# Optimization experiments

Hardware: AMD Instinct MI355X
Metric: run time of the kernel (lower is better)

## Reference

```python
import math
import jax
import jax.numpy as jnp
from jax import lax
import numpy as np

D_MODEL = 2048
BATCH = 2
SEQ = 4096
DEPTH = 4

GRID_W = 64
CTX_LEN = 256
N_MIXERS = 3
EPS = 1e-6
ROPE_BASE = 10000.0
N_MOD = 6

DA_HEAD_DIM = 128
DA_HEADS = D_MODEL // (2 * DA_HEAD_DIM)
DA_WIDTH = 2 * DA_HEADS * DA_HEAD_DIM
DA_Q_BLOCK = 128

SG_CHUNK = 128
SG_GROUP_DIM = 128
SG_WIDTH = D_MODEL
SG_GROUPS = SG_WIDTH // SG_GROUP_DIM

RET_HEADS = D_MODEL // 256
RET_KEY_DIM = D_MODEL // RET_HEADS
RET_VAL_DIM = 2 * D_MODEL // RET_HEADS
RET_CHUNK = 128

FFN_HIDDEN = -((-8 * D_MODEL) // (3 * 256)) * 256


def rms_norm(x, gain=None):
    xf = x.astype(jnp.float32)
    y = (xf * lax.rsqrt(jnp.mean(xf * xf, axis=-1, keepdims=True) + EPS)).astype(x.dtype)
    return y if gain is None else y * gain


def modulate(h, shift, scale):
    return h * (1.0 + scale) + shift


def axial_rope_tables(n_tokens, head_dim, dtype):
    rows = n_tokens // GRID_W
    row = jnp.broadcast_to(jnp.arange(rows)[:, None], (rows, GRID_W)).reshape(-1).astype(jnp.float32)
    col = jnp.broadcast_to(jnp.arange(GRID_W)[None, :], (rows, GRID_W)).reshape(-1).astype(jnp.float32)
    n_freq = head_dim // 4
    inv_freq = ROPE_BASE ** (-jnp.arange(n_freq, dtype=jnp.float32) / n_freq)
    ang = jnp.concatenate([row[:, None] * inv_freq, col[:, None] * inv_freq], axis=-1)
    return jnp.cos(ang).astype(dtype), jnp.sin(ang).astype(dtype)


def apply_rope(x, cos, sin):
    shape = (x.shape[1],) + (1,) * (x.ndim - 3) + (cos.shape[-1],)
    cos = cos.reshape(shape)
    sin = sin.reshape(shape)
    x1, x2 = jnp.split(x, 2, axis=-1)
    return jnp.concatenate([x1 * cos - x2 * sin, x1 * sin + x2 * cos], axis=-1)


def swiglu(h, w_gate_up, w_down):
    a, g = jnp.split(h @ w_gate_up, 2, axis=-1)
    return (jax.nn.silu(a) * g) @ w_down


def diff_attn_core(q, k, v, lam, scale):
    s = jnp.einsum('bqhmd,bkhmd->bhmqk', q, k).astype(jnp.float32) * scale
    p = jax.nn.softmax(s, axis=-1)
    p_diff = p[:, :, 0] - lam * p[:, :, 1]
    return jnp.einsum('bhqk,bkhe->bqhe', p_diff.astype(v.dtype), v)


def diff_attention_mixer(hx, hc, w_qkv, w_o, lam_vecs, subln_g, lambda_init, cos, sin, need_ctx):
    def proj(h):
        b, n, _ = h.shape
        q, k, v = jnp.split(h @ w_qkv, 3, axis=-1)
        return (q.reshape(b, n, DA_HEADS, 2, DA_HEAD_DIM),
                k.reshape(b, n, DA_HEADS, 2, DA_HEAD_DIM),
                v.reshape(b, n, DA_HEADS, 2 * DA_HEAD_DIM))

    qx, kx, vx = proj(hx)
    qc, kc, vc = proj(hc)
    qx = apply_rope(qx, cos, sin)
    kx = apply_rope(kx, cos, sin)
    lv = lam_vecs.astype(jnp.float32)
    lam = jnp.exp(jnp.sum(lv[0] * lv[1])) - jnp.exp(jnp.sum(lv[2] * lv[3])) + lambda_init
    scale = DA_HEAD_DIM ** -0.5

    k_all = jnp.concatenate([kc, kx], axis=1)
    v_all = jnp.concatenate([vc, vx], axis=1)
    b, n = qx.shape[0], qx.shape[1]
    nb = n // DA_Q_BLOCK
    qb = qx.reshape(b, nb, DA_Q_BLOCK, DA_HEADS, 2, DA_HEAD_DIM).swapaxes(0, 1)
    ox = lax.map(lambda qq: diff_attn_core(qq, k_all, v_all, lam, scale), qb)
    ox = ox.swapaxes(0, 1).reshape(b, n, DA_HEADS, 2 * DA_HEAD_DIM)

    def finish(o):
        bb, nn = o.shape[0], o.shape[1]
        o = rms_norm(o, subln_g) * (1.0 - lambda_init)
        return o.reshape(bb, nn, DA_WIDTH) @ w_o

    yx = finish(ox)
    yc = finish(diff_attn_core(qc, kc, vc, lam, scale)) if need_ctx else None
    return yx, yc


def spatial_gating_mixer(h, w_in, v_gain, w_s, b_s, w_out):
    b, n, _ = h.shape
    z = jax.nn.gelu(h @ w_in, approximate=False)
    u, v = jnp.split(z, 2, axis=-1)
    v = rms_norm(v, v_gain)
    v = v.reshape(b, n // SG_CHUNK, SG_CHUNK, SG_GROUPS, SG_GROUP_DIM)
    v = jnp.einsum('gpq,bcqgd->bcpgd', w_s, v) + b_s.T[:, :, None]
    return (u * v.reshape(b, n, SG_WIDTH)) @ w_out


def retention_chunk_scan(q, k, v, log_gamma, state0):
    b, n, h, _ = q.shape
    dv = v.shape[-1]
    nc = n // RET_CHUNK

    def chunks(t):
        return t.reshape(b, nc, RET_CHUNK, h, t.shape[-1]).transpose(1, 0, 3, 2, 4)

    pos = jnp.arange(RET_CHUNK, dtype=jnp.float32)
    dist = pos[:, None] - pos[None, :]
    decay = jnp.where(dist >= 0, jnp.exp(log_gamma[:, None, None] * jnp.maximum(dist, 0.0)), 0.0)
    xi = jnp.exp(log_gamma[:, None] * (pos + 1.0))[..., None]
    zeta = jnp.exp(log_gamma[:, None] * (RET_CHUNK - 1.0 - pos))[..., None]
    g_chunk = jnp.exp(log_gamma * RET_CHUNK)[:, None, None]

    def step(s, qkv):
        qc, kc, vc = qkv
        scores = jnp.einsum('bhqd,bhkd->bhqk', qc, kc) * decay
        o = jnp.einsum('bhqk,bhke->bhqe', scores, vc) + jnp.einsum('bhqd,bhde->bhqe', qc, s) * xi
        s = g_chunk * s + jnp.einsum('bhkd,bhke->bhde', kc * zeta, vc)
        return s, o.astype(jnp.float32)

    s_final, o = lax.scan(step, state0, (chunks(q), chunks(k), chunks(v)))
    o = o.transpose(1, 0, 3, 2, 4).reshape(b, n, h, dv)
    return o, s_final


def retention_mixer(hx, hc, w_q, w_k, w_v, w_g, w_o, decay_param, cos, sin, need_ctx):
    log_gamma = -jnp.exp(decay_param.astype(jnp.float32))

    def proj(h):
        b, n, _ = h.shape
        q = (h @ w_q).reshape(b, n, RET_HEADS, RET_KEY_DIM)
        k = (h @ w_k).reshape(b, n, RET_HEADS, RET_KEY_DIM) * (RET_KEY_DIM ** -0.5)
        v = (h @ w_v).reshape(b, n, RET_HEADS, RET_VAL_DIM)
        return q, k, v

    qx, kx, vx = proj(hx)
    qx = apply_rope(qx, cos, sin)
    kx = apply_rope(kx, cos, sin)
    qc, kc, vc = proj(hc)
    s0 = jnp.zeros((hx.shape[0], RET_HEADS, RET_KEY_DIM, RET_VAL_DIM), jnp.float32)

    def flip(t):
        return jnp.flip(t, axis=1)

    oc_f, sc_f = retention_chunk_scan(qc, kc, vc, log_gamma[0], s0)
    oc_b, sc_b = retention_chunk_scan(flip(qc), flip(kc), flip(vc), log_gamma[1], s0)
    ox_f, _ = retention_chunk_scan(qx, kx, vx, log_gamma[0], sc_f)
    ox_b, _ = retention_chunk_scan(flip(qx), flip(kx), flip(vx), log_gamma[1], sc_b)

    def finish(o, h):
        b, n, _ = h.shape
        o = rms_norm(o).astype(h.dtype).reshape(b, n, RET_HEADS * RET_VAL_DIM)
        return (jax.nn.silu(h @ w_g) * o) @ w_o

    yx = finish(ox_f + flip(ox_b), hx)
    yc = finish(oc_f + flip(oc_b), hc) if need_ctx else None
    return yx, yc


def setup_inputs(seed: int = 0) -> dict:
    key = jax.random.key(seed)
    keys = iter(jax.random.split(key, 40))

    def nrm(shape, std=1.0):
        return jax.random.normal(next(keys), shape, jnp.float32) * std

    d = D_MODEL
    n_a, n_b, n_c = [len(range(kind, DEPTH, N_MIXERS)) for kind in range(N_MIXERS)]
    gamma = 1.0 - 2.0 ** (-5.0 - np.arange(RET_HEADS))
    decay0 = jnp.asarray(np.log(-np.log(gamma)), jnp.float32)
    ret_qk = RET_HEADS * RET_KEY_DIM
    ret_v = RET_HEADS * RET_VAL_DIM
    return {
        'x': nrm((BATCH, SEQ, d)),
        'c': nrm((BATCH, d)),
        'ctx': nrm((BATCH, CTX_LEN, d)),
        'c_ctx': nrm((d,)),
        'ada_w': nrm((DEPTH, d, N_MOD * d), 0.5 * d ** -0.5),
        'ada_b': nrm((DEPTH, N_MOD * d), 0.01),
        'norm_mix_g': 1.0 + nrm((DEPTH, d), 0.02),
        'norm_ffn_g': 1.0 + nrm((DEPTH, d), 0.02),
        'ffn_w_gate_up': nrm((DEPTH, d, 2 * FFN_HIDDEN), d ** -0.5),
        'ffn_w_down': nrm((DEPTH, FFN_HIDDEN, d), FFN_HIDDEN ** -0.5),
        'da_w_qkv': nrm((n_a, d, 3 * DA_WIDTH), d ** -0.5),
        'da_w_o': nrm((n_a, DA_WIDTH, d), DA_WIDTH ** -0.5),
        'da_lambda': nrm((n_a, 4, DA_HEAD_DIM), 0.1),
        'da_subln_g': 1.0 + nrm((n_a, 2 * DA_HEAD_DIM), 0.02),
        'sg_w_in': nrm((n_b, d, 2 * SG_WIDTH), d ** -0.5),
        'sg_v_g': 1.0 + nrm((n_b, SG_WIDTH), 0.02),
        'sg_w_s': nrm((n_b, SG_GROUPS, SG_CHUNK, SG_CHUNK), SG_CHUNK ** -0.5),
        'sg_b_s': 1.0 + nrm((n_b, SG_GROUPS, SG_CHUNK), 0.02),
        'sg_w_out': nrm((n_b, SG_WIDTH, d), SG_WIDTH ** -0.5),
        'ret_w_q': nrm((n_c, d, ret_qk), d ** -0.5),
        'ret_w_k': nrm((n_c, d, ret_qk), d ** -0.5),
        'ret_w_v': nrm((n_c, d, ret_v), d ** -0.5),
        'ret_w_g': nrm((n_c, d, ret_v), d ** -0.5),
        'ret_w_o': nrm((n_c, ret_v, d), ret_v ** -0.5),
        'ret_decay': decay0 + nrm((n_c, 2, RET_HEADS), 0.05),
        'final_norm_g': 1.0 + nrm((d,), 0.02),
    }


def reference(x, c, ctx, c_ctx, ada_w, ada_b, norm_mix_g, norm_ffn_g, ffn_w_gate_up, ffn_w_down,
              da_w_qkv, da_w_o, da_lambda, da_subln_g,
              sg_w_in, sg_v_g, sg_w_s, sg_b_s, sg_w_out,
              ret_w_q, ret_w_k, ret_w_v, ret_w_g, ret_w_o, ret_decay, final_norm_g):
    n_lat = x.shape[1]
    da_cos, da_sin = axial_rope_tables(n_lat, DA_HEAD_DIM, x.dtype)
    ret_cos, ret_sin = axial_rope_tables(n_lat, RET_KEY_DIM, x.dtype)
    silu_c = jax.nn.silu(c)
    silu_cc = jax.nn.silu(c_ctx)

    for i in range(DEPTH):
        last = i == DEPTH - 1
        kind = i % N_MIXERS
        j = i // N_MIXERS
        mod_x = (silu_c @ ada_w[i] + ada_b[i])[:, None, :]
        mod_c = silu_cc @ ada_w[i] + ada_b[i]
        sx1, cx1, gx1, sx2, cx2, gx2 = jnp.split(mod_x, N_MOD, axis=-1)
        sc1, cc1, gc1, sc2, cc2, gc2 = jnp.split(mod_c, N_MOD, axis=-1)

        hx = modulate(rms_norm(x, norm_mix_g[i]), sx1, cx1)
        hc = modulate(rms_norm(ctx, norm_mix_g[i]), sc1, cc1)
        if kind == 0:
            lambda_init = 0.8 - 0.6 * math.exp(-0.3 * i)
            yx, yc = diff_attention_mixer(hx, hc, da_w_qkv[j], da_w_o[j], da_lambda[j], da_subln_g[j],
                                          lambda_init, da_cos, da_sin, not last)
        elif kind == 1:
            yx = spatial_gating_mixer(hx, sg_w_in[j], sg_v_g[j], sg_w_s[j], sg_b_s[j], sg_w_out[j])
            yc = None if last else spatial_gating_mixer(hc, sg_w_in[j], sg_v_g[j], sg_w_s[j], sg_b_s[j], sg_w_out[j])
        else:
            yx, yc = retention_mixer(hx, hc, ret_w_q[j], ret_w_k[j], ret_w_v[j], ret_w_g[j], ret_w_o[j],
                                     ret_decay[j], ret_cos, ret_sin, not last)

        x = x + gx1 * yx
        x = x + gx2 * swiglu(modulate(rms_norm(x, norm_ffn_g[i]), sx2, cx2), ffn_w_gate_up[i], ffn_w_down[i])
        if not last:
            ctx = ctx + gc1 * yc
            ctx = ctx + gc2 * swiglu(modulate(rms_norm(ctx, norm_ffn_g[i]), sc2, cc2),
                                     ffn_w_gate_up[i], ffn_w_down[i])

    return rms_norm(x, final_norm_g)
```

## Files before the change

### kernel.hip

```cpp
#include <hip/hip_runtime.h>
#include <cstdio>
#include <cstdint>

constexpr int DM = 2048, NB = 2, SEQ = 4096, CTXL = 256, TB = SEQ + CTXL  , MALL = NB * TB  ;
constexpr int FFH = 5632, DEPTH = 4;
constexpr float EPSN = 1e-6f;

namespace pg8 {
#define PG8_LAS __attribute__((address_space(3)))
typedef unsigned short bf16_t;
typedef short bf16x8 __attribute__((ext_vector_type(8)));
typedef float f32x4 __attribute__((ext_vector_type(4)));
typedef unsigned u32x4 __attribute__((ext_vector_type(4)));
constexpr int BM = 256, BK = 64, HALF = 128, HTB = HALF * BK * 2  , STAGE_BYTES = 8 * HTB, NXCD = 8, WGM = 8;

__host__ __device__ __forceinline__ int lds_byte(int r, int c) { const int st = (r >> 4) * 2 + (c >> 5), rr = r & 15, cc = c & 31, ob = rr * 64 + cc * 2; return st * 1024 + (ob ^ (((ob >> 9) & 1) << 5)); }
__host__ __device__ __forceinline__ void stage_rc(int b, int& R, int& C) { const int st = b / 1024, sb = b % 1024, swz = sb ^ (((sb >> 9) & 1) << 5); R = (st >> 1) * 16 + swz / 64; C = (st & 1) * 32 + (swz % 64) / 2; }
__host__ __device__ __forceinline__ int perm32(int rho) { const int n = rho >> 4, i = rho & 15; return 8 * (i >> 2) + 4 * n + (i & 3); }

struct Unit { int pm, pn, k0, nt, slab; };
struct Gemm { const bf16_t* A; const bf16_t* Bt; int M, N, K; };


struct Order {
    int nM, nN, nwg, G, c, skip, ntk, S, snt;
    __device__ __forceinline__ void init(int nM_, int nN_, int G_, int c_, int skip_, int ntk_, int S_, int snt_) { nM = nM_; nN = nN_; nwg = nM * nN; G = G_; c = c_; skip = skip_; ntk = ntk_; S = S_; snt = snt_; }
    __device__ __forceinline__ bool next(int i, Unit& u) const {
        const long L = (long)i * G + c;
        if (L >= nwg) {
            const int s = (int)(L - nwg); if (s >= 2 * nN * S) return false;
            const int cu = s / S, part = s - cu * S; u.pm = (cu >= nN) ? 17 : 0; u.pn = (cu >= nN) ? cu - nN : cu; u.k0 = part * snt; u.nt = snt; u.slab = part; return true;
        }
        int wgid = (int)L; { const int q = nwg / NXCD, r = nwg % NXCD, xcd = wgid % NXCD, off = wgid / NXCD; wgid = (xcd < r ? xcd * (q + 1) : r * (q + 1) + (xcd - r) * q) + off; }
        const int nig = WGM * nN, gid = wgid / nig, fm = gid * WGM, gsz = (nM - fm) < WGM ? (nM - fm) : WGM;
        int pm = fm + ((wgid % nig) % gsz); u.pn = (wgid % nig) / gsz;
        if (skip) pm = pm + 1 + (pm >= 16 ? 1 : 0);
        u.pm = pm; u.k0 = 0; u.nt = ntk; u.slab = -1; return true;
    }
    __device__ __forceinline__ void a_ready(const Unit&) const {}
    __device__ __forceinline__ void done(const Unit&) const {}
};

typedef float f32x2_t __attribute__((ext_vector_type(2))); typedef __bf16 bf16x2_t __attribute__((ext_vector_type(2)));
__device__ __forceinline__ unsigned cvt_pk_bf16(float lo, float hi) { f32x2_t v = {lo, hi}; bf16x2_t b = __builtin_convertvector(v, bf16x2_t); return __builtin_bit_cast(unsigned, b); }
typedef float f32x2 __attribute__((ext_vector_type(2)));
__device__ __forceinline__ f32x2 gelu_pk(f32x2 v) {
    const f32x2 av = __builtin_elementwise_abs(v), d = av * 0.2316418882f + 1.0f;
    f32x2 t; t.x = __builtin_amdgcn_rcpf(d.x); t.y = __builtin_amdgcn_rcpf(d.y);
    f32x2 q = t * 0.5307027145f + (-0.7265760135f); q = q * t + 0.7107068705f; q = q * t + (-0.142248368f); q = q * t + 0.127414796f; q = q * t;
    const f32x2 s = (v * v) * (-0.72134752044f);
    f32x2 e; e.x = __builtin_amdgcn_exp2f(s.x); e.y = __builtin_amdgcn_exp2f(s.y);
    const f32x2 m = v * (q * e), r = v - m;
    f32x2 o; o.x = v.x < 0.f ? m.x : r.x; o.y = v.y < 0.f ? m.y : r.y; return o;
}
__device__ __forceinline__ f32x4 gelu4(f32x4 v) { const f32x2 a = gelu_pk((f32x2){v[0], v[1]}), b = gelu_pk((f32x2){v[2], v[3]}); return (f32x4){a.x, a.y, b.x, b.y}; }
__device__ __forceinline__ float silu1(float x) { return x * __builtin_amdgcn_rcpf(1.0f + __builtin_amdgcn_exp2f(-1.4426950408889634f * x)); }
__device__ __forceinline__ f32x4 silu4(f32x4 v) { return (f32x4){silu1(v[0]), silu1(v[1]), silu1(v[2]), silu1(v[3])}; }
__device__ __forceinline__ u32x4 pack8(f32x4 a, f32x4 b) { u32x4 w; w.x = cvt_pk_bf16(a[0], a[1]); w.y = cvt_pk_bf16(a[2], a[3]); w.z = cvt_pk_bf16(b[0], b[1]); w.w = cvt_pk_bf16(b[2], b[3]); return w; }
__device__ __forceinline__ int cvec_of_panel(int pm) { return (pm % 17 == 0) ? 2 : pm / 17; }

struct EpiRes {
    static constexpr bool PERM = false, AFTER_DRAIN = false;
    float* X; const float* modl; int gofs; float* SL; float pscale;
    __device__ __forceinline__ void operator()(const f32x4 (&acc)[2][2][4][2], const Unit& u, int wr, int wc, int fr, int fq) const {
        const int col0 = u.pn * BM + wc * 32 + 4 * fq;
        if (u.slab >= 0) {
            const int crow0 = (u.pm == 17 ? 256 : 0) + wr * 64 + fr; float* base = SL + ((size_t)u.slab * 512 + crow0) * DM + col0;
#pragma unroll
            for (int ai = 0; ai < 2; ++ai)
#pragma unroll
                for (int m = 0; m < 4; ++m) { float* rowp = base + (size_t)(ai * HALF + m * 16) * DM;
#pragma unroll
                    for (int bj = 0; bj < 2; ++bj)
#pragma unroll
                        for (int n = 0; n < 2; ++n) *(f32x4*)(rowp + bj * HALF + n * 16) = acc[ai][bj][m][n]; }
            return;
        }
        const float* gate = modl + cvec_of_panel(u.pm) * 12288 + gofs;
        const int row0 = u.pm * BM + wr * 64 + fr;
        f32x4 gv[2][2];
#pragma unroll
        for (int bj = 0; bj < 2; ++bj)
#pragma unroll
            for (int n = 0; n < 2; ++n) gv[bj][n] = *(const f32x4*)(gate + col0 + bj * HALF + n * 16) * pscale;
#pragma unroll
        for (int ai = 0; ai < 2; ++ai)
#pragma unroll
            for (int m = 0; m < 4; ++m) { float* rowp = X + (size_t)(row0 + ai * HALF + m * 16) * DM + col0;
#pragma unroll
                for (int bj = 0; bj < 2; ++bj)
#pragma unroll
                    for (int n = 0; n < 2; ++n) { f32x4* p = (f32x4*)(rowp + bj * HALF + n * 16); *p = *p + gv[bj][n] * acc[ai][bj][m][n]; } }
    }
};
struct EpiSwiglu {
    static constexpr bool PERM = true, AFTER_DRAIN = false;
    bf16_t* H;
    __device__ __forceinline__ void operator()(const f32x4 (&acc)[2][2][4][2], const Unit& u, int wr, int wc, int fr, int fq) const {
        const int row0 = u.pm * BM + wr * 64 + fr, col0 = u.pn * HALF + wc * 32 + 8 * fq;
#pragma unroll
        for (int ai = 0; ai < 2; ++ai)
#pragma unroll
            for (int m = 0; m < 4; ++m) { bf16_t* rowp = H + (size_t)(row0 + ai * HALF + m * 16) * FFH + col0;
                const f32x4 o0 = silu4(acc[ai][0][m][0]) * acc[ai][1][m][0], o1 = silu4(acc[ai][0][m][1]) * acc[ai][1][m][1];
                *(u32x4*)rowp = pack8(o0, o1); }
    }
};
struct EpiQkvDa {
    static constexpr bool PERM = true, AFTER_DRAIN = false;
    bf16_t *Q, *K, *V; const float *rc, *rs;
    __device__ __forceinline__ void operator()(const f32x4 (&acc)[2][2][4][2], const Unit& u, int wr, int wc, int fr, int fq) const {
        const int row0 = u.pm * BM + wr * 64 + fr;
        if (u.pn >= 16) {
            const int col0 = (u.pn - 16) * BM + wc * 32 + 8 * fq;
#pragma unroll
            for (int ai = 0; ai < 2; ++ai)
#pragma unroll
                for (int m = 0; m < 4; ++m) { bf16_t* rowp = V + (size_t)(row0 + ai * HALF + m * 16) * DM + col0;
#pragma unroll
                    for (int bj = 0; bj < 2; ++bj) *(u32x4*)(rowp + bj * HALF) = pack8(acc[ai][bj][m][0], acc[ai][bj][m][1]); }
        } else {
            bf16_t* dst = (u.pn < 8) ? Q : K; const int h = u.pn & 7;
            const bool lat = (u.pm % 17) != 0; const int tb = (u.pm / 17) * TB + CTXL;
            const int mp = wc >> 1, dd0 = (wc & 1) * 32 + 8 * fq, colb = h * 256 + mp * 128 + dd0;
#pragma unroll
            for (int ai = 0; ai < 2; ++ai)
#pragma unroll
                for (int m = 0; m < 4; ++m) { const int row = row0 + ai * HALF + m * 16;
                    f32x4 o1a = acc[ai][0][m][0], o1b = acc[ai][0][m][1], o2a = acc[ai][1][m][0], o2b = acc[ai][1][m][1];
                    if (lat) { const size_t to = (size_t)(row - tb) * 64 + dd0;
                        const f32x4 ca = *(const f32x4*)(rc + to), cb = *(const f32x4*)(rc + to + 4), sa = *(const f32x4*)(rs + to), sb = *(const f32x4*)(rs + to + 4);
                        const f32x4 x1a = o1a, x1b = o1b, x2a = o2a, x2b = o2b;
                        o1a = x1a * ca - x2a * sa; o2a = x1a * sa + x2a * ca; o1b = x1b * cb - x2b * sb; o2b = x1b * sb + x2b * cb; }
                    bf16_t* rowp = dst + (size_t)row * DM + colb;
                    *(u32x4*)rowp = pack8(o1a, o1b); *(u32x4*)(rowp + 64) = pack8(o2a, o2b); }
        }
    }
};
struct EpiSgIn {
    static constexpr bool PERM = true, AFTER_DRAIN = false;
    bf16_t *U, *V; float* VSS;
    __device__ __forceinline__ void operator()(const f32x4 (&acc)[2][2][4][2], const Unit& u, int wr, int wc, int fr, int fq) const {
        const int row0 = u.pm * BM + wr * 64 + fr; const bool isv = u.pn >= 8;
        bf16_t* dst = isv ? V : U; const int col0 = (u.pn & 7) * BM + wc * 32 + 8 * fq;
#pragma unroll
        for (int ai = 0; ai < 2; ++ai)
#pragma unroll
            for (int m = 0; m < 4; ++m) { const int row = row0 + ai * HALF + m * 16; bf16_t* rowp = dst + (size_t)row * DM + col0; float ss = 0.f;
#pragma unroll
                for (int bj = 0; bj < 2; ++bj) { const f32x4 v0 = gelu4(acc[ai][bj][m][0]), v1 = gelu4(acc[ai][bj][m][1]);
                    ss += (v0[0] * v0[0] + v0[1] * v0[1]) + (v0[2] * v0[2] + v0[3] * v0[3]) + (v1[0] * v1[0] + v1[1] * v1[1]) + (v1[2] * v1[2] + v1[3] * v1[3]);
                    *(u32x4*)(rowp + bj * HALF) = pack8(v0, v1); }
                if (isv) { ss += __shfl_xor(ss, 16); ss += __shfl_xor(ss, 32); if (fq == 0) VSS[(size_t)row * 32 + (u.pn - 8) * 4 + wc] = ss; } }
    }
};
struct EpiRet {
    static constexpr bool PERM = true, AFTER_DRAIN = false;
    bf16_t *Q, *K, *V, *Gt; const float *rc, *rs;
    __device__ __forceinline__ void operator()(const f32x4 (&acc)[2][2][4][2], const Unit& u, int wr, int wc, int fr, int fq) const {
        const int row0 = u.pm * BM + wr * 64 + fr;
        if (u.pn >= 16) {
            const bool isg = u.pn >= 32; bf16_t* dst = isg ? Gt : V; const int col0 = ((u.pn - 16) & 15) * BM + wc * 32 + 8 * fq;
#pragma unroll
            for (int ai = 0; ai < 2; ++ai)
#pragma unroll
                for (int m = 0; m < 4; ++m) { bf16_t* rowp = dst + (size_t)(row0 + ai * HALF + m * 16) * 4096 + col0;
#pragma unroll
                    for (int bj = 0; bj < 2; ++bj) { f32x4 v0 = acc[ai][bj][m][0], v1 = acc[ai][bj][m][1]; if (isg) { v0 = silu4(v0); v1 = silu4(v1); }
                        *(u32x4*)(rowp + bj * HALF) = pack8(v0, v1); } }
        } else {
            const bool isk = u.pn >= 8; bf16_t* dst = isk ? K : Q; const int h = u.pn & 7; const float sc = isk ? 0.0625f : 1.0f;
            const bool lat = (u.pm % 17) != 0; const int tb = (u.pm / 17) * TB + CTXL;
            const int p0 = wc * 32 + 8 * fq, colb = h * 256 + p0;
#pragma unroll
            for (int ai = 0; ai < 2; ++ai)
#pragma unroll
                for (int m = 0; m < 4; ++m) { const int row = row0 + ai * HALF + m * 16;
                    f32x4 o1a = acc[ai][0][m][0], o1b = acc[ai][0][m][1], o2a = acc[ai][1][m][0], o2b = acc[ai][1][m][1];
                    if (lat) { const size_t to = (size_t)(row - tb) * 128 + p0;
                        const f32x4 ca = *(const f32x4*)(rc + to), cb = *(const f32x4*)(rc + to + 4), sa = *(const f32x4*)(rs + to), sb = *(const f32x4*)(rs + to + 4);
                        const f32x4 x1a = o1a, x1b = o1b, x2a = o2a, x2b = o2b;
                        o1a = x1a * ca - x2a * sa; o2a = x1a * sa + x2a * ca; o1b = x1b * cb - x2b * sb; o2b = x1b * sb + x2b * cb; }
                    bf16_t* rowp = dst + (size_t)row * DM + colb;
                    *(u32x4*)rowp = pack8(o1a * sc, o1b * sc); *(u32x4*)(rowp + 128) = pack8(o2a * sc, o2b * sc); }
        }
    }
};

template <class Epi, class Sched, bool ALIGN_EPI = false, bool SP2 = false>
__device__ __forceinline__ void gemm_phase(const int tid, PG8_LAS unsigned char* lds, const Gemm g, const Sched& S, const Epi& E) {
    const int wid = __builtin_amdgcn_readfirstlane(tid >> 6), lane = tid & 63, wr = wid >> 2, wc = wid & 3, fr = lane & 15, fq = lane >> 4;
    const int K = g.K;
    unsigned voffA[2], voffB[2];
#pragma unroll
    for (int i = 0; i < 2; ++i) { int R, C; stage_rc(tid * 16 + i * 8192, R, C); const int Rb = Epi::PERM ? ((R & ~31) + perm32(R & 31)) : R;
        voffA[i] = (unsigned)(R * K + C) * 2u; voffB[i] = (unsigned)(Rb * K + C) * 2u; }
    const size_t kstep = (size_t)(BK * 2);
    const size_t hstep = (size_t)HALF * K * 2;
    const size_t tstep = 2 * hstep;
    const unsigned ldsw = (unsigned)wid * 1024u;
    const int aoff = lds_byte(wr * 64 + fr, fq * 8), boff = lds_byte(wc * 32 + fr, fq * 8);
#define PG8_SA(b, h) (((b) * 2 + (h)) * HTB)
#define PG8_SB(b, h) ((4 + (b) * 2 + (h)) * HTB)
#define PG8_STAGE(bufoff, gbase, voff) do { _Pragma("unroll") for (int _i = 0; _i < 2; ++_i) \
        __builtin_amdgcn_global_load_lds((const unsigned*)((const char*)(gbase) + (voff)[_i]), (PG8_LAS unsigned*)(lds + (bufoff) + ldsw + _i * 8192), 16, 0, 0); } while (0)
#define PG8_LDA(dst, b, h) do { _Pragma("unroll") for (int m = 0; m < 4; ++m) _Pragma("unroll") for (int k = 0; k < 2; ++k) dst[m][k] = *(const PG8_LAS bf16x8*)(lds + PG8_SA(b, h) + aoff + m * 2048 + k * 1024); } while (0)
#define PG8_LDB(dst, b, h) do { _Pragma("unroll") for (int n = 0; n < 2; ++n) _Pragma("unroll") for (int k = 0; k < 2; ++k) dst[n][k] = *(const PG8_LAS bf16x8*)(lds + PG8_SB(b, h) + boff + n * 2048 + k * 1024); } while (0)
#define PG8_MMA(ai, bj, At, Bt) do { __builtin_amdgcn_s_setprio(1); _Pragma("unroll") for (int m = 0; m < 4; ++m) _Pragma("unroll") for (int n = 0; n < 2; ++n) _Pragma("unroll") for (int k = 0; k < 2; ++k) \
        acc[ai][bj][m][n] = __builtin_amdgcn_mfma_f32_16x16x32_bf16(Bt[n][k], At[m][k], acc[ai][bj][m][n], 0, 0, 0); __builtin_amdgcn_s_setprio(0); } while (0)
#define PG8_WAIT_V(n) asm volatile("s_waitcnt vmcnt(" #n ")" ::: "memory")
#define PG8_WAIT_L(n) asm volatile("s_waitcnt lgkmcnt(" #n ")" ::: "memory")
#define PG8_BAR __builtin_amdgcn_s_barrier()
#define PG8_SCHED __builtin_amdgcn_sched_barrier(0)
    Unit cur, nxt; int ui = 0;
    if (!S.next(0, cur)) return;
    f32x4 acc[2][2][4][2];
#pragma unroll
    for (int a = 0; a < 2; ++a)
#pragma unroll
        for (int b = 0; b < 2; ++b)
#pragma unroll
            for (int m = 0; m < 4; ++m)
#pragma unroll
                for (int n = 0; n < 2; ++n) acc[a][b][m][n] = (f32x4){0.f, 0.f, 0.f, 0.f};
    bf16x8 At[4][2], B0[2][2], B1[2][2];
    const char* cA = (const char*)g.A + (size_t)cur.pm * tstep + (size_t)cur.k0 * kstep; const char* cB = (const char*)g.Bt + (size_t)cur.pn * tstep + (size_t)cur.k0 * kstep;
    int nt = cur.nt;
    S.a_ready(cur);
    if constexpr (SP2) {
        PG8_STAGE(PG8_SB(0, 0), cB, voffB); PG8_STAGE(PG8_SB(0, 1), cB + hstep, voffB); PG8_STAGE(PG8_SA(0, 0), cA, voffA); PG8_STAGE(PG8_SA(0, 1), cA + hstep, voffA);
        if (wr == 1) PG8_BAR;
        PG8_WAIT_V(2); PG8_BAR;
        PG8_STAGE(PG8_SB(1, 0), cB + kstep, voffB); PG8_STAGE(PG8_SA(1, 0), cA + kstep, voffA); PG8_STAGE(PG8_SB(1, 1), cB + hstep + kstep, voffB);
        PG8_WAIT_V(6); PG8_BAR;
    } else {
        PG8_STAGE(PG8_SB(0, 0), cB, voffB); PG8_STAGE(PG8_SA(0, 0), cA, voffA); PG8_STAGE(PG8_SB(0, 1), cB + hstep, voffB); PG8_STAGE(PG8_SA(0, 1), cA + hstep, voffA);
        if (wr == 1) PG8_BAR;
        PG8_WAIT_V(4); PG8_BAR;
        PG8_STAGE(PG8_SB(1, 0), cB + kstep, voffB); PG8_STAGE(PG8_SA(1, 0), cA + kstep, voffA); PG8_STAGE(PG8_SB(1, 1), cB + hstep + kstep, voffB);
        PG8_WAIT_V(6); PG8_BAR;
    }
    for (;;) {
        const bool has_next = S.next(ui + 1, nxt);
        const char* nA = has_next ? (const char*)g.A + (size_t)nxt.pm * tstep + (size_t)nxt.k0 * kstep : cA; const char* nB = has_next ? (const char*)g.Bt + (size_t)nxt.pn * tstep + (size_t)nxt.k0 * kstep : cB;
        for (int t = 0; t < nt; t += 2) {
            const bool last = (t == nt - 2);
            const char* a1 = cA + (size_t)(t + 1) * kstep;
            const char* a2 = last ? nA : cA + (size_t)(t + 2) * kstep; const char* b2 = last ? nB : cB + (size_t)(t + 2) * kstep;
            const char* a3 = a2 + kstep; const char* b3 = b2 + kstep;
            if (last && has_next) S.a_ready(nxt);
            if constexpr (SP2) {
            PG8_LDB(B0, 0, 0); PG8_LDB(B1, 0, 1); PG8_SCHED; PG8_LDA(At, 0, 0); PG8_STAGE(PG8_SA(1, 1), a1 + hstep, voffA);
            PG8_WAIT_V(8); PG8_WAIT_L(0); PG8_BAR; PG8_MMA(0, 0, At, B0); PG8_MMA(0, 1, At, B1); PG8_BAR; PG8_SCHED;
            PG8_LDA(At, 0, 1); PG8_STAGE(PG8_SB(0, 0), b2, voffB); PG8_STAGE(PG8_SB(0, 1), b2 + hstep, voffB); PG8_STAGE(PG8_SA(0, 0), a2, voffA);
            PG8_WAIT_V(8); PG8_WAIT_L(0); PG8_BAR; PG8_MMA(1, 0, At, B0); PG8_MMA(1, 1, At, B1); PG8_BAR; PG8_SCHED;
            PG8_LDB(B0, 1, 0); PG8_LDB(B1, 1, 1); PG8_SCHED; PG8_LDA(At, 1, 0); PG8_STAGE(PG8_SA(0, 1), a2 + hstep, voffA);
            PG8_WAIT_V(8); PG8_WAIT_L(0); PG8_BAR; PG8_MMA(0, 0, At, B0); PG8_MMA(0, 1, At, B1); PG8_BAR; PG8_SCHED;
            PG8_LDA(At, 1, 1); PG8_STAGE(PG8_SB(1, 0), b3, voffB); PG8_STAGE(PG8_SB(1, 1), b3 + hstep, voffB); PG8_STAGE(PG8_SA(1, 0), a3, voffA);
            PG8_WAIT_V(8); PG8_WAIT_L(0); PG8_BAR; PG8_MMA(1, 0, At, B0); PG8_MMA(1, 1, At, B1); PG8_BAR; PG8_SCHED;
            } else {
            PG8_LDB(B0, 0, 0); PG8_SCHED; PG8_LDA(At, 0, 0); PG8_STAGE(PG8_SA(1, 1), a1 + hstep, voffA);
            PG8_WAIT_L(8); PG8_BAR; PG8_WAIT_L(0); PG8_MMA(0, 0, At, B0); PG8_BAR; PG8_SCHED;
            PG8_LDB(B1, 0, 1); PG8_STAGE(PG8_SB(0, 0), b2, voffB);
            PG8_BAR; PG8_WAIT_L(0); PG8_MMA(0, 1, At, B1); PG8_BAR;
            PG8_LDA(At, 0, 1); PG8_STAGE(PG8_SA(0, 0), a2, voffA);
            PG8_BAR; PG8_WAIT_L(0); PG8_MMA(1, 0, At, B0); PG8_BAR; PG8_SCHED;
            PG8_STAGE(PG8_SB(0, 1), b2 + hstep, voffB);
            PG8_WAIT_V(6); PG8_BAR; PG8_MMA(1, 1, At, B1); PG8_BAR;
            PG8_LDB(B0, 1, 0); PG8_SCHED; PG8_LDA(At, 1, 0); PG8_STAGE(PG8_SA(0, 1), a2 + hstep, voffA);
            PG8_WAIT_L(8); PG8_BAR; PG8_WAIT_L(0); PG8_MMA(0, 0, At, B0); PG8_BAR; PG8_SCHED;
            PG8_LDB(B1, 1, 1); PG8_STAGE(PG8_SB(1, 0), b3, voffB);
            PG8_BAR; PG8_WAIT_L(0); PG8_MMA(0, 1, At, B1); PG8_BAR;
            PG8_LDA(At, 1, 1); PG8_STAGE(PG8_SA(1, 0), a3, voffA);
            PG8_BAR; PG8_WAIT_L(0); PG8_MMA(1, 0, At, B0); PG8_BAR; PG8_SCHED;
            PG8_STAGE(PG8_SB(1, 1), b3 + hstep, voffB);
            PG8_WAIT_V(6); PG8_BAR; PG8_MMA(1, 1, At, B1); PG8_BAR;
            }
        }
        if constexpr (ALIGN_EPI) { if (wr == 0) PG8_BAR; }
        if constexpr (!Epi::AFTER_DRAIN) { E(acc, cur, wr, wc, fr, fq); S.done(cur); }
        if (!has_next) break;
#pragma unroll
        for (int a = 0; a < 2; ++a)
#pragma unroll
            for (int b = 0; b < 2; ++b)
#pragma unroll
                for (int m = 0; m < 4; ++m)
#pragma unroll
                    for (int n = 0; n < 2; ++n) acc[a][b][m][n] = (f32x4){0.f, 0.f, 0.f, 0.f};
        cur = nxt; cA = nA; cB = nB; nt = nxt.nt; ++ui;
        if constexpr (ALIGN_EPI) { if (wr == 1) PG8_BAR; }
    }
    PG8_WAIT_V(0);
    if constexpr (!ALIGN_EPI) { if (wr == 0) PG8_BAR; }
    PG8_BAR;
    if constexpr (Epi::AFTER_DRAIN) { E.fused(acc, cur, wr, wc, fr, fq, lds, wid, lane); S.done(cur); }
#undef PG8_SA
#undef PG8_SB
#undef PG8_STAGE
#undef PG8_LDA
#undef PG8_LDB
#undef PG8_MMA
#undef PG8_WAIT_V
#undef PG8_WAIT_L
#undef PG8_BAR
#undef PG8_SCHED
}
}
namespace att {
typedef unsigned short bf16;
constexpr int   D = 128, NW = 8, QBLK = 32, KVBLK = 64;
constexpr float SCALE = 0.088388347648318440f;
constexpr float THR = 8.f;
#ifndef ATT_SDEPTH
#define ATT_SDEPTH 1
#endif
constexpr int SDEPTH = ATT_SDEPTH;
constexpr size_t SHM_V = KVBLK * D * 2, SHM_K = KVBLK * D * 2, SHM_ATTN = 2 * SHM_V + 2 * SHM_K + NW * 64 * 4;
using bf16x8 = __attribute__((ext_vector_type(8))) short;
using s16x4  = __attribute__((ext_vector_type(4))) short;
using f32x16 = __attribute__((ext_vector_type(16))) float;
using f32x8  = __attribute__((ext_vector_type(8))) float;
using u32x4  = __attribute__((ext_vector_type(4))) unsigned;
#define KSWZ(row, colB) ((row) * 256 + ((colB) ^ (((row) & 7) << 4)))
#define SBAR() __builtin_amdgcn_sched_barrier(0)
__device__ __forceinline__ int crow(int r, int hi) { return (r & 3) + 8 * (r >> 2) + 4 * hi; }
__device__ __forceinline__ unsigned cvtpk(float lo, float hi) {
  unsigned r; asm volatile("v_cvt_pk_bf16_f32 %0, %1, %2" : "=v"(r) : "v"(lo), "v"(hi)); return r;
}
__device__ __forceinline__ void partialSM(f32x16& p0, f32x16& p1, float& m_reg, float& mn, float& alpha) {
  constexpr float C = SCALE * 1.4426950408889634f;
  float pmax = p0[0]; for (int r = 1; r < 16; ++r) pmax = fmaxf(pmax, p0[r]); for (int r = 0; r < 16; ++r) pmax = fmaxf(pmax, p1[r]);
  { auto rr = __builtin_amdgcn_permlane32_swap(__float_as_uint(pmax), __float_as_uint(pmax), false, false);
    pmax = fmaxf(__uint_as_float(rr[0]), __uint_as_float(rr[1])); }
  if (__builtin_expect(__all(pmax - m_reg <= THR / SCALE), 1)) { mn = m_reg; alpha = 1.f; }
  else { mn = fmaxf(m_reg, pmax); alpha = __builtin_amdgcn_exp2f((m_reg - mn) * C); m_reg = mn; }
  float mnC = -mn * C;
  for (int r = 0; r < 16; ++r) p0[r] = fmaf(p0[r], C, mnC); for (int r = 0; r < 16; ++r) p1[r] = fmaf(p1[r], C, mnC);
  for (int r = 0; r < 16; ++r) p0[r] = __builtin_amdgcn_exp2f(p0[r]);
}
__device__ __forceinline__ void finishSM(f32x16& p0, f32x16& p1, float alpha, float& l_reg, bf16x8& pa0, bf16x8& pa1, bf16x8& pa2, bf16x8& pa3) {
  for (int r = 0; r < 16; ++r) p1[r] = __builtin_amdgcn_exp2f(p1[r]);
  float ps = 0; for (int r = 0; r < 16; ++r) ps += p0[r]; for (int r = 0; r < 16; ++r) ps += p1[r];
  { auto rr = __builtin_amdgcn_permlane32_swap(__float_as_uint(ps), __float_as_uint(ps), false, false);
    ps = __uint_as_float(rr[0]) + __uint_as_float(rr[1]); }
  l_reg = l_reg * alpha + ps;
#define PK4(P, BASE, OUT) do { unsigned a0 = cvtpk(P[BASE + 0], P[BASE + 1]), a1 = cvtpk(P[BASE + 2], P[BASE + 3]);   \
    unsigned b0 = cvtpk(P[BASE + 4], P[BASE + 5]), b1 = cvtpk(P[BASE + 6], P[BASE + 7]);                              \
    auto r0 = __builtin_amdgcn_permlane32_swap(a0, b0, false, false); auto r1 = __builtin_amdgcn_permlane32_swap(a1, b1, false, false); \
    u32x4 w = {r0[0], r1[0], r0[1], r1[1]}; OUT = *reinterpret_cast<bf16x8*>(&w); } while (0)
  PK4(p0, 0, pa0); PK4(p0, 8, pa1); PK4(p1, 0, pa2); PK4(p1, 8, pa3);
#undef PK4
}
__device__ __forceinline__ void qkt(f32x16& p0, f32x16& p1, const bf16* Ks, const bf16x8* qr, int r32, int hi) {
  p0 = f32x16{}; p1 = f32x16{};
  for (int d0 = 0; d0 < 8; ++d0) { int cb = (d0 * 16 + hi * 8) * 2;
    bf16x8 b0 = *reinterpret_cast<const bf16x8*>((const char*)Ks + KSWZ(r32, cb));
    bf16x8 b1 = *reinterpret_cast<const bf16x8*>((const char*)Ks + KSWZ(32 + r32, cb));
    p0 = __builtin_amdgcn_mfma_f32_32x32x16_bf16(b0, qr[d0], p0, 0, 0, 0);
    p1 = __builtin_amdgcn_mfma_f32_32x32x16_bf16(b1, qr[d0], p1, 0, 0, 0); }
}
__device__ __forceinline__ int v_st(int k, int c) { const int kk = (k & ~0xC) | ((k & 4) << 1) | ((k & 8) >> 1); return ((kk >> 3) * 4 + (c >> 5)) * 512 + ((kk & 7) * 32 + (c & 31)) * 2; }
__device__ __forceinline__ int v_rd_base(int lane) { return ((lane & 3) << 3) | (((lane >> 2) & 3) << 6) | (((lane >> 4) & 1) << 5) | (((lane >> 5) & 1) << 8); }
constexpr int v_rd_off(int d0, int ks, int half) { return d0 * 512 + ks * 4096 + half * 2048; }
template <int OFF> __device__ __forceinline__ s16x4 tr_read(int vb) {
  s16x4 r; asm volatile("ds_read_b64_tr_b16 %0, %1 offset:%2" : "=&v"(r) : "v"(vb), "i"(OFF) : "memory"); return r;
}
template <int D0> __device__ __forceinline__ void pv_one(f32x16& od, int vb, bf16x8 pa0, bf16x8 pa1, bf16x8 pa2, bf16x8 pa3) {
  const s16x4 l0 = tr_read<v_rd_off(D0, 0, 0)>(vb), h0 = tr_read<v_rd_off(D0, 0, 1)>(vb), l1 = tr_read<v_rd_off(D0, 1, 0)>(vb), h1 = tr_read<v_rd_off(D0, 1, 1)>(vb);
  const s16x4 l2 = tr_read<v_rd_off(D0, 2, 0)>(vb), h2 = tr_read<v_rd_off(D0, 2, 1)>(vb), l3 = tr_read<v_rd_off(D0, 3, 0)>(vb), h3 = tr_read<v_rd_off(D0, 3, 1)>(vb);
  asm volatile("s_waitcnt lgkmcnt(0)" ::: "memory"); SBAR();
#define PK(L, H) (bf16x8){L[0], L[1], L[2], L[3], H[0], H[1], H[2], H[3]}
  od = __builtin_amdgcn_mfma_f32_32x32x16_bf16(pa0, PK(l0, h0), od, 0, 0, 0);
  od = __builtin_amdgcn_mfma_f32_32x32x16_bf16(pa1, PK(l1, h1), od, 0, 0, 0);
  od = __builtin_amdgcn_mfma_f32_32x32x16_bf16(pa2, PK(l2, h2), od, 0, 0, 0);
  od = __builtin_amdgcn_mfma_f32_32x32x16_bf16(pa3, PK(l3, h3), od, 0, 0, 0);
#undef PK
}
__device__ __forceinline__ void pv_d0(f32x16* o, int vb, bf16x8 pa0, bf16x8 pa1, bf16x8 pa2, bf16x8 pa3) {
  pv_one<0>(o[0], vb, pa0, pa1, pa2, pa3); pv_one<1>(o[1], vb, pa0, pa1, pa2, pa3); pv_one<2>(o[2], vb, pa0, pa1, pa2, pa3); pv_one<3>(o[3], vb, pa0, pa1, pa2, pa3);
}

template <int LDQ, int LDK, int LDO>
__device__ __forceinline__ void attn_dense_body(const int tid, const bf16* __restrict__ Qb, const bf16* __restrict__ Kh, const bf16* __restrict__ Vh,
                                                float* __restrict__ Ob, int seq, char* lds) {

  const int wid = tid >> 6, lane = tid & 63, r32 = lane & 31, hi = lane >> 5;
  bf16* V_lds = (bf16*)lds; bf16* K_lds = (bf16*)(lds + 2 * SHM_V);
  float* ws = (float*)(lds + 2 * SHM_V + 2 * SHM_K) + wid * 64; float* li_l = ws; float* al_l = ws + 32;
  float m_reg = -1e30f, l_reg = 0; f32x16 o[4] = {}; bf16x8 qr[8];
  const bf16* Qw = Qb + (long)(wid * QBLK + r32) * LDQ + hi * 8;
#pragma unroll
  for (int d0 = 0; d0 < 8; ++d0) qr[d0] = *reinterpret_cast<const bf16x8*>(Qw + d0 * 16);
  const int sr = tid >> 4, sc = (tid & 15) * 8, vst0 = v_st(sr, sc), vst1 = v_st(32 + sr, sc);
  const int vb0 = (int)(uintptr_t)V_lds + v_rd_base(lane);
  struct { bf16x8 vs0, vs1, ks0, ks1; } sr_[SDEPTH];
#define SLOAD(i, k0) do { sr_[i].vs0 = (*reinterpret_cast<const bf16x8*>(&Vh[(long)((k0) + sr) * LDK + sc])); sr_[i].vs1 = (*reinterpret_cast<const bf16x8*>(&Vh[(long)((k0) + 32 + sr) * LDK + sc])); \
    sr_[i].ks0 = (*reinterpret_cast<const bf16x8*>(&Kh[(long)((k0) + sr) * LDK + sc])); sr_[i].ks1 = (*reinterpret_cast<const bf16x8*>(&Kh[(long)((k0) + 32 + sr) * LDK + sc])); } while (0)
#define SWRITE(b, i) do { *(bf16x8*)((char*)V_lds + (b) * SHM_V + vst0) = sr_[i].vs0;          \
    *(bf16x8*)((char*)V_lds + (b) * SHM_V + vst1) = sr_[i].vs1; int kc = sc * 2;               \
    *(bf16x8*)((char*)K_lds + (b) * SHM_K + KSWZ(sr, kc)) = sr_[i].ks0;                       \
    *(bf16x8*)((char*)K_lds + (b) * SHM_K + KSWZ(32 + sr, kc)) = sr_[i].ks1; } while (0)
#define SWAIT() do { if constexpr (SDEPTH == 2) asm volatile("s_waitcnt vmcnt(4)" ::: "memory"); else asm volatile("s_waitcnt vmcnt(0)" ::: "memory"); } while (0)
#define RESC(a) do { if (__any((a) < 1.f)) { if (hi == 0) al_l[r32] = (a); asm volatile("s_waitcnt lgkmcnt(0)" ::: "memory"); \
    for (int d = 0; d < 4; ++d) for (int r = 0; r < 16; ++r) o[d][r] *= al_l[crow(r, hi)]; } } while (0)
  f32x16 pA0, pA1, pB0, pB1; float mnA, mnB, alA, alB; bf16x8 pa0, pa1, pa2, pa3; const int NT = seq / KVBLK;
  constexpr int SE = 0, SO = SDEPTH - 1;
  SLOAD(SE, 0); asm volatile("s_waitcnt vmcnt(0)" ::: "memory"); SWRITE(0, SE); __syncthreads();
  qkt(pA0, pA1, K_lds, qr, r32, hi); partialSM(pA0, pA1, m_reg, mnA, alA);
  SLOAD(SO, KVBLK); if constexpr (SDEPTH == 2) { if (2 < NT) SLOAD(SE, 2 * KVBLK); }
  SWAIT(); SWRITE(1, SO); __syncthreads();
  for (int j = 1; j + 1 < NT; j += 2) {
    SBAR(); qkt(pB0, pB1, (bf16*)((char*)K_lds + SHM_K), qr, r32, hi);
    finishSM(pA0, pA1, alA, l_reg, pa0, pa1, pa2, pa3); SBAR();
    SLOAD(SO, (j + SDEPTH) * KVBLK); SBAR();
    pv_d0(o, vb0, pa0, pa1, pa2, pa3); partialSM(pB0, pB1, m_reg, mnB, alB);
    __syncthreads(); SWAIT(); SWRITE(0, SE);
    RESC(alB); __syncthreads();
    SBAR(); qkt(pA0, pA1, K_lds, qr, r32, hi);
    finishSM(pB0, pB1, alB, l_reg, pa0, pa1, pa2, pa3); SBAR();
    if (SDEPTH == 1 || j + 3 < NT) SLOAD(SE, (j + 1 + SDEPTH) * KVBLK); SBAR();
    pv_d0(o, vb0 + (int)SHM_V, pa0, pa1, pa2, pa3); partialSM(pA0, pA1, m_reg, mnA, alA);
    __syncthreads(); SWAIT(); SWRITE(1, SO);
    RESC(alA); __syncthreads();
  }
  SBAR(); qkt(pB0, pB1, (bf16*)((char*)K_lds + SHM_K), qr, r32, hi);
  finishSM(pA0, pA1, alA, l_reg, pa0, pa1, pa2, pa3); SBAR();
  pv_d0(o, vb0, pa0, pa1, pa2, pa3); partialSM(pB0, pB1, m_reg, mnB, alB);
  __syncthreads(); RESC(alB);
  finishSM(pB0, pB1, alB, l_reg, pa0, pa1, pa2, pa3); SBAR();
  pv_d0(o, vb0 + (int)SHM_V, pa0, pa1, pa2, pa3);
  if (hi == 0) li_l[r32] = l_reg; asm volatile("s_waitcnt lgkmcnt(0)" ::: "memory");
  float rli[16];
#pragma unroll
  for (int r = 0; r < 16; ++r) rli[r] = __builtin_amdgcn_rcpf(li_l[crow(r, hi)]);
  float* Ow = Ob + (long)(wid * QBLK) * LDO;
#pragma unroll
  for (int r = 0; r < 16; ++r) { int orow = crow(r, hi);
    for (int d0 = 0; d0 < 4; ++d0) Ow[(long)orow * LDO + d0 * 32 + r32] = o[d0][r] * rli[r]; }
#undef SLOAD
#undef SWRITE
#undef SWAIT
#undef RESC
}
}
#define GAS __attribute__((address_space(1)))
#define LAS __attribute__((address_space(3)))
typedef unsigned short bf16;
typedef unsigned v4u __attribute__((ext_vector_type(4)));
typedef unsigned v2u __attribute__((ext_vector_type(2)));
typedef float f32x4 __attribute__((ext_vector_type(4)));
typedef short bf16x8 __attribute__((ext_vector_type(8)));
typedef GAS unsigned gu32;
#define RLX_AGENT __ATOMIC_RELAXED, __HIP_MEMORY_SCOPE_AGENT
#define LDS_WAIT() asm volatile("s_waitcnt lgkmcnt(0)" ::: "memory")
#define LDS_BARRIER() do { asm volatile("s_waitcnt lgkmcnt(0)" ::: "memory"); __builtin_amdgcn_s_barrier(); asm volatile("" ::: "memory"); } while (0)
#define VM_WAIT() asm volatile("s_waitcnt vmcnt(0)" ::: "memory")
__device__ __forceinline__ unsigned f2bf(float f) { unsigned u = __builtin_bit_cast(unsigned, f); return (u + 0x7fffu + ((u >> 16) & 1u)) >> 16; }
__device__ __forceinline__ unsigned pk2(float lo, float hi) { return f2bf(lo) | (f2bf(hi) << 16); }
__device__ __forceinline__ float bf_lo(unsigned w) { return __builtin_bit_cast(float, w << 16); }
__device__ __forceinline__ float bf_hi(unsigned w) { return __builtin_bit_cast(float, w & 0xffff0000u); }
__device__ __forceinline__ float wave_sum(float v) {
#pragma unroll
    for (int o = 1; o < 64; o <<= 1) v += __shfl_xor(v, o);
    return v;
}
__device__ __forceinline__ f32x4 mfma16(bf16x8 a, bf16x8 b, f32x4 c) { return __builtin_amdgcn_mfma_f32_16x16x32_bf16(a, b, c, 0, 0, 0); }

__device__ __forceinline__ const float* in_ptr(const LAS unsigned long long* TBL, int i) {
    const unsigned long long v = TBL[i]; const unsigned lo = __builtin_amdgcn_readfirstlane((unsigned)v), hi = __builtin_amdgcn_readfirstlane((unsigned)(v >> 32));
    return (const float*)(const GAS float*)(uintptr_t)(((unsigned long long)hi << 32) | lo);
}
#define INP(i) in_ptr(TBL, i)

typedef short v4i16_t __attribute__((ext_vector_type(4)));
__device__ __forceinline__ v4i16_t lds_tr(const LAS unsigned char* p) { return __builtin_amdgcn_ds_read_tr16_b64_v4i16((LAS v4i16_t*)p); }
__device__ __forceinline__ bf16x8 cat8(v4i16_t lo, v4i16_t hi) { return __builtin_shufflevector(lo, hi, 0, 1, 2, 3, 4, 5, 6, 7); }
__device__ __forceinline__ int imgb_off(int row, int ch) { return 256 * row + 16 * (ch ^ (((row & 3) << 2) | ((row >> 2) & 3))); }

#define XB_TMO      128
#define XB_XCNT(j)  (256  + 64 * (j))
#define XB_XSUB(j)  (1280 + 64 * (j))
#define XB_XGEN(j)  (2304 + 64 * (j))
#define XB_TOP      3328
#define XB_TOPGEN   3392
#define XCD_BAR_WORDS 3456
#define XB_SPIN_CAP (1u << 18)

__device__ __forceinline__ unsigned xb_ld(unsigned* p)              { return __hip_atomic_load(p, __ATOMIC_RELAXED, __HIP_MEMORY_SCOPE_AGENT); }
__device__ __forceinline__ unsigned xb_add(unsigned* p, unsigned v) { return __hip_atomic_fetch_add(p, v, __ATOMIC_RELAXED, __HIP_MEMORY_SCOPE_AGENT); }
__device__ __forceinline__ unsigned xb_xcc_id() { return (unsigned)__builtin_amdgcn_s_getreg((3 << 11) | 20) & 0xFu; }
#define XB_SPIN(cond, bar) do { unsigned _sp = 0; while (cond) { __builtin_amdgcn_s_sleep(1); \
    if ((++_sp & 255u) == 0u) { if (xb_ld(&(bar)[XB_TMO])) break; if (_sp > XB_SPIN_CAP) { atomicAdd(&(bar)[XB_TMO], 1u); break; } } } } while (0)

struct XcdBarrier {
    unsigned* bar; unsigned x;
    volatile LAS unsigned* st;
};

__device__ __forceinline__ XcdBarrier xcd_barrier_post(unsigned* bar, volatile LAS unsigned* st) {
    XcdBarrier b; b.bar = bar; b.x = xb_xcc_id(); b.st = st;
    if (threadIdx.x == 0) (void)xb_add(&bar[XB_XCNT(b.x)], 1u);
    return b;
}
__device__ __forceinline__ void xcd_barrier_complete(unsigned* bar, unsigned x, unsigned& nloc, unsigned& nx) {
    const unsigned G = gridDim.x * gridDim.y * gridDim.z;
    unsigned sum, cnt, mine, sp = 0u;
    for (;;) {
        sum = 0u; cnt = 0u; mine = 0u;
#pragma unroll
        for (unsigned j = 0; j < 16; ++j) { const unsigned c = xb_ld(&bar[XB_XCNT(j)]); sum += c; cnt += (c > 0u) ? 1u : 0u; mine = (j == x) ? c : mine; }
        if (sum == G) break;
        __builtin_amdgcn_s_sleep(1);
        if ((++sp & 255u) == 0u) { if (xb_ld(&bar[XB_TMO])) break; if (sp > XB_SPIN_CAP) { atomicAdd(&bar[XB_TMO], 1u); break; } }
    }
    nloc = mine > 0u ? mine : 1u; nx = cnt > 0u ? cnt : 1u;
}

__device__ __forceinline__ void xcd_barrier(const XcdBarrier& b) {
    asm volatile("s_waitcnt vmcnt(0)" ::: "memory");
    __syncthreads();
    if (threadIdx.x == 0) {
        unsigned* bar = b.bar;
        __builtin_amdgcn_s_waitcnt(0);
        unsigned nloc = b.st[0], nx = b.st[1];
        if (nloc == 0u) { xcd_barrier_complete(bar, b.x, nloc, nx); b.st[0] = nloc; b.st[1] = nx; }
        const unsigned old = xb_add(&bar[XB_XSUB(b.x)], 1u);
        const unsigned gen = old / nloc;
        if (old + 1u == (gen + 1u) * nloc) {
            __builtin_amdgcn_fence(__ATOMIC_RELEASE, "agent");
            asm volatile("s_waitcnt vmcnt(0)" ::: "memory");
            const unsigned og = xb_add(&bar[XB_TOP], 1u);
            const unsigned tg = og / nx;
            if (og + 1u == (tg + 1u) * nx) xb_add(&bar[XB_TOPGEN], 1u);
            else XB_SPIN(xb_ld(&bar[XB_TOPGEN]) == tg, bar);
            __builtin_amdgcn_fence(__ATOMIC_ACQUIRE, "agent");
            xb_add(&bar[XB_XGEN(b.x)], 1u);
            asm volatile("s_waitcnt vmcnt(0)" ::: "memory");
        } else {
            XB_SPIN(xb_ld(&bar[XB_XGEN(b.x)]) == gen, bar);
            __builtin_amdgcn_fence(__ATOMIC_ACQUIRE, "agent");
            asm volatile("s_waitcnt vmcnt(0)" ::: "memory");
        }
    }
    __syncthreads();
}
constexpr size_t MiB = 1u << 20;
constexpr size_t WS_CTL = 0, CTL_ZERO_BYTES = 1 * MiB;
constexpr size_t WS_MODP = 1 * MiB;
constexpr size_t WS_MOD = 6 * MiB;
constexpr size_t WS_RCDA = 7 * MiB, WS_RSDA = 8 * MiB;
constexpr size_t WS_RCRT = 9 * MiB, WS_RSRT = 11 * MiB;
constexpr size_t WS_VSS = 13 * MiB;
constexpr size_t WS_WQKV = 16 * MiB;
constexpr size_t WS_WODA = 64 * MiB;
constexpr size_t WS_WSGI = 80 * MiB, WS_WSGO = 96 * MiB;
constexpr size_t WS_WRET = 104 * MiB, WS_WRETO = 152 * MiB;
constexpr size_t WS_WGU = 168 * MiB;
constexpr size_t WS_WD = 344 * MiB;
constexpr size_t WS_X = 432 * MiB;
constexpr size_t WS_HN = 500 * MiB;
constexpr size_t WS_HID = 534 * MiB;
constexpr size_t WS_ACT = 628 * MiB;
constexpr size_t WS_SLAB = 1308 * MiB;
constexpr size_t WS_END = 1352 * MiB;
constexpr size_t A34 = 34 * MiB;
constexpr int CW_BAR = 4096;

constexpr int LDS_BYTES = 147456, MISC_OFF = 139264;

struct Args { const float* in[26]; float* out; unsigned char* ws; int ph_lo, ph_hi; };
enum { I_X = 0, I_C, I_CTX, I_CCTX, I_ADAW, I_ADAB, I_NMG, I_NFG, I_WGU, I_WD, I_DAQKV, I_DAO, I_DALAM, I_DASUB, I_SGIN, I_SGVG, I_SGWS, I_SGBS, I_SGOUT,
       I_RQ, I_RK, I_RV, I_RG, I_RO, I_RDEC, I_FNG };

struct TJob { const float* W; bf16* WT; int K, N, kind, row_off; };
__device__ __forceinline__ int dest_row(int kind, int n0) {
    if (kind == 1) {
        if (n0 >= 4096) return n0;
        const int sec = n0 >> 11, r = n0 & 2047, h = r >> 8, m = (r >> 7) & 1, hf = (r >> 6) & 1;
        return sec * 2048 + h * 256 + hf * 128 + m * 64;
    }
    if (kind == 2) {
        if (n0 < FFH) return (n0 >> 7) * 256 + (n0 & 127);
        const int n1 = n0 - FFH; return (n1 >> 7) * 256 + 128 + (n1 & 127);
    }
    return n0;
}
__device__ __forceinline__ void transpose_item(const TJob& J, int item, LAS bf16* scr, int lane) {
    const int nblk = J.N >> 6, kb = item / nblk, nb = item - kb * nblk, k0 = kb << 6, n0 = nb << 6;
    const int drow = J.row_off + dest_row(J.kind, n0);
    const float* src = J.W + (size_t)(k0 + (lane >> 4)) * J.N + n0 + 4 * (lane & 15);
    f32x4 v[16];
#pragma unroll
    for (int i = 0; i < 16; ++i) v[i] = *(const f32x4*)(src + (size_t)(4 * i) * J.N);
#pragma unroll
    for (int i = 0; i < 16; ++i) { const int kk = (lane >> 4) + 4 * i; LAS unsigned* d = (LAS unsigned*)(scr + kk * 66 + 4 * (lane & 15));
        d[0] = pg8::cvt_pk_bf16(v[i].x, v[i].y); d[1] = pg8::cvt_pk_bf16(v[i].z, v[i].w); }
    LDS_WAIT();
    const int c = lane & 7;
#pragma unroll
    for (int j = 0; j < 8; ++j) { const int n = (lane >> 3) + 8 * j; const LAS bf16* s = scr + (8 * c) * 66 + n;
        v4u o; o.x = (unsigned)s[0] | ((unsigned)s[66] << 16); o.y = (unsigned)s[132] | ((unsigned)s[198] << 16);
        o.z = (unsigned)s[264] | ((unsigned)s[330] << 16); o.w = (unsigned)s[396] | ((unsigned)s[462] << 16);
        *(v4u*)(J.WT + (size_t)(drow + n) * J.K + k0 + 8 * c) = o; }
    LDS_WAIT();
}
__device__ __forceinline__ void gemv_item(const float* ada_w, float* MODP, const LAS float* SC, int it, int lane) {
    const int l = it / 384, rem = it - l * 384, ks = rem / 48, nc = rem - ks * 48;
    const float* Wp = ada_w + ((size_t)l * 2048 + ks * 256) * 12288 + nc * 256 + 4 * lane;
    f32x4 a0 = {0.f, 0.f, 0.f, 0.f}, a1 = a0, a2 = a0;
    for (int k = 0; k < 256; k += 16) {
        f32x4 w[16];
#pragma unroll
        for (int i = 0; i < 16; ++i) w[i] = *(const f32x4*)(Wp + (size_t)(k + i) * 12288);
#pragma unroll
        for (int i = 0; i < 16; ++i) { const int kk = ks * 256 + k + i; const float s0 = SC[kk], s1 = SC[2048 + kk], s2 = SC[4096 + kk];
            a0 += w[i] * s0; a1 += w[i] * s1; a2 += w[i] * s2; }
    }
    float* o = MODP + ((size_t)(ks * 4 + l) * 3) * 12288 + nc * 256 + 4 * lane;
    *(f32x4*)o = a0; *(f32x4*)(o + 12288) = a1; *(f32x4*)(o + 24576) = a2;
}

__device__ __forceinline__ void prologue_phase(const LAS unsigned long long* TBL, unsigned char* ws, LAS unsigned char* lds, int tid, int lane, int wave, int gw, int NGW) {
    LAS float* SC = (LAS float*)(lds + 69632);
    for (int idx = tid; idx < 3 * 2048; idx += 512) { const float cv = (idx < 4096) ? INP(I_C)[idx] : INP(I_CCTX)[idx - 4096]; SC[idx] = cv / (1.0f + __expf(-cv)); }
    __syncthreads();
    LAS bf16* scr = (LAS bf16*)(lds + wave * 8448);
    constexpr int N_GEMV = 4 * 8 * 48, N_T = 53248, N_XC = MALL, N_ROPE = SEQ, N_ALL = N_GEMV + N_T + N_XC + N_ROPE;
    for (int it = gw; it < N_ALL; it += NGW) {
        if (it < N_GEMV) { gemv_item(INP(I_ADAW), (float*)(ws + WS_MODP), SC, it, lane); continue; }
        int r = it - N_GEMV;
        if (r < N_T) {
            TJob J; bool found = false;
#define TJ(src_, dst_, K_, N_, kind_, ro_) { const int n_ = ((K_) >> 6) * ((N_) >> 6); if (!found) { if (r < n_) { J.W = (src_); J.WT = (bf16*)(dst_); J.K = (K_); J.N = (N_); J.kind = (kind_); J.row_off = (ro_); found = true; } else r -= n_; } }
            TJ(INP(I_WGU), ws + WS_WGU, 2048, 11264, 2, 0)
            TJ(INP(I_WGU) + (size_t)1 * 2048 * 11264, ws + WS_WGU + 44 * MiB, 2048, 11264, 2, 0)
            TJ(INP(I_WGU) + (size_t)2 * 2048 * 11264, ws + WS_WGU + 88 * MiB, 2048, 11264, 2, 0)
            TJ(INP(I_WGU) + (size_t)3 * 2048 * 11264, ws + WS_WGU + 132 * MiB, 2048, 11264, 2, 0)
            TJ(INP(I_WD), ws + WS_WD, 5632, 2048, 0, 0)
            TJ(INP(I_WD) + (size_t)1 * 5632 * 2048, ws + WS_WD + 22 * MiB, 5632, 2048, 0, 0)
            TJ(INP(I_WD) + (size_t)2 * 5632 * 2048, ws + WS_WD + 44 * MiB, 5632, 2048, 0, 0)
            TJ(INP(I_WD) + (size_t)3 * 5632 * 2048, ws + WS_WD + 66 * MiB, 5632, 2048, 0, 0)
            TJ(INP(I_DAQKV), ws + WS_WQKV, 2048, 6144, 1, 0)
            TJ(INP(I_DAQKV) + (size_t)2048 * 6144, ws + WS_WQKV + 24 * MiB, 2048, 6144, 1, 0)
            TJ(INP(I_DAO), ws + WS_WODA, 2048, 2048, 0, 0)
            TJ(INP(I_DAO) + (size_t)2048 * 2048, ws + WS_WODA + 8 * MiB, 2048, 2048, 0, 0)
            TJ(INP(I_SGIN), ws + WS_WSGI, 2048, 4096, 0, 0)
            TJ(INP(I_SGOUT), ws + WS_WSGO, 2048, 2048, 0, 0)
            TJ(INP(I_RQ), ws + WS_WRET, 2048, 2048, 0, 0)
            TJ(INP(I_RK), ws + WS_WRET, 2048, 2048, 0, 2048)
            TJ(INP(I_RV), ws + WS_WRET, 2048, 4096, 0, 4096)
            TJ(INP(I_RG), ws + WS_WRET, 2048, 4096, 0, 8192)
            TJ(INP(I_RO), ws + WS_WRETO, 4096, 2048, 0, 0)
#undef TJ
            if (found) transpose_item(J, r, scr, lane);
            continue;
        }
        r -= N_T;
        if (r < N_XC) {
            const int b = r / TB, i = r - b * TB;
            const float* src = (i < CTXL) ? INP(I_CTX) + (size_t)(b * CTXL + i) * DM : INP(I_X) + (size_t)(b * SEQ + i - CTXL) * DM;
            float* dst = (float*)(ws + WS_X) + (size_t)r * DM;
#pragma unroll
            for (int j = 0; j < 8; ++j) *(f32x4*)(dst + 256 * j + 4 * lane) = *(const f32x4*)(src + 256 * j + 4 * lane);
            continue;
        }
        r -= N_XC;
        {
            const float rowp = (float)(r >> 6), colp = (float)(r & 63);
            { const int f = lane & 31; const float inv = __builtin_amdgcn_exp2f(-(float)f * (13.287712379549449f / 32.0f)); const float ang = ((lane < 32) ? rowp : colp) * inv;
              const float rev = ang * 0.15915494309189535f, fr = rev - floorf(rev);
              ((float*)(ws + WS_RCDA))[(size_t)r * 64 + lane] = __builtin_amdgcn_cosf(fr); ((float*)(ws + WS_RSDA))[(size_t)r * 64 + lane] = __builtin_amdgcn_sinf(fr); }
#pragma unroll
            for (int q = 0; q < 2; ++q) { const int j = lane + 64 * q, f = j & 63; const float inv = __builtin_amdgcn_exp2f(-(float)f * (13.287712379549449f / 64.0f)); const float ang = ((j < 64) ? rowp : colp) * inv;
              const float rev = ang * 0.15915494309189535f, fr = rev - floorf(rev);
              ((float*)(ws + WS_RCRT))[(size_t)r * 128 + j] = __builtin_amdgcn_cosf(fr); ((float*)(ws + WS_RSRT))[(size_t)r * 128 + j] = __builtin_amdgcn_sinf(fr); }
        }
    }
    __syncthreads();
}
__device__ __forceinline__ void modreduce_phase(const LAS unsigned long long* TBL, unsigned char* ws, int gtid, int gthreads) {
    const float* MODP = (const float*)(ws + WS_MODP); float* MOD = (float*)(ws + WS_MOD);
    for (int idx = gtid; idx < 36864; idx += gthreads) {
        const int e = idx * 4, l = e / 36864, rem = e - l * 36864, j = rem / 12288, n = rem - j * 12288;
        f32x4 s = *(const f32x4*)(INP(I_ADAB) + l * 12288 + n);
#pragma unroll
        for (int ks = 0; ks < 8; ++ks) s += *(const f32x4*)(MODP + ((size_t)(ks * 4 + l) * 3 + j) * 12288 + n);
        *(f32x4*)(MOD + e) = s;
    }
}
__device__ __forceinline__ void norm_phase(LAS unsigned char* lds, int tid, int lane, int gw, int NGW, float* X, bf16* HN, const float* gain, const float* modl, int sofs, int cofs, bool skipctx, const float* SL, int nslab, const float* sgate) {
    LAS float* A = (LAS float*)lds; LAS float* Bv = A + 3 * 2048;
    for (int idx = tid; idx < 3 * 2048; idx += 512) { const int j = idx >> 11, c = idx & 2047; A[idx] = gain[c] * (1.0f + modl[j * 12288 + cofs + c]); Bv[idx] = modl[j * 12288 + sofs + c]; }
    __syncthreads();
    for (int r = gw; r < MALL; r += NGW) {
        const int b = r / TB, i = r - b * TB, jv = (i < CTXL) ? 2 : b;
        if (skipctx && jv == 2) continue;
        float* xr = X + (size_t)r * DM + 4 * lane;
        f32x4 v[8]; float ss = 0.f;
#pragma unroll
        for (int j = 0; j < 8; ++j) v[j] = *(const f32x4*)(xr + 256 * j);
        if (jv == 2 && nslab > 0) {
            const float* sl = SL + (size_t)(b * CTXL + i) * DM + 4 * lane;
#pragma unroll
            for (int j = 0; j < 8; ++j) { f32x4 t = {0.f, 0.f, 0.f, 0.f};
                for (int s = 0; s < nslab; ++s) t += *(const f32x4*)(sl + (size_t)s * 512 * DM + 256 * j);
                v[j] += t * *(const f32x4*)(sgate + 256 * j + 4 * lane); *(f32x4*)(xr + 256 * j) = v[j]; }
        }
#pragma unroll
        for (int j = 0; j < 8; ++j) ss += (v[j].x * v[j].x + v[j].y * v[j].y) + (v[j].z * v[j].z + v[j].w * v[j].w);
        ss = wave_sum(ss); const float rstd = 1.0f / sqrtf(ss * (1.0f / 2048.0f) + EPSN);
        const LAS float* Aj = A + jv * 2048 + 4 * lane; const LAS float* Bj = Bv + jv * 2048 + 4 * lane;
        bf16* hr = HN + (size_t)r * DM + 4 * lane;
#pragma unroll
        for (int j = 0; j < 8; ++j) { const f32x4 aa = *(const LAS f32x4*)(Aj + 256 * j), bb = *(const LAS f32x4*)(Bj + 256 * j); const f32x4 h = v[j] * rstd * aa + bb;
            v2u o; o.x = pg8::cvt_pk_bf16(h.x, h.y); o.y = pg8::cvt_pk_bf16(h.z, h.w); *(v2u*)(hr + 256 * j) = o; }
    }
    __syncthreads();
}
__device__ __forceinline__ void final_norm_phase(int lane, int gw, int NGW, const float* X, float* out, const float* gain) {
    for (int r = gw; r < NB * SEQ; r += NGW) {
        const int b = r / SEQ, t = r - b * SEQ; const float* xr = X + (size_t)(b * TB + CTXL + t) * DM + 4 * lane;
        f32x4 v[8]; float ss = 0.f;
#pragma unroll
        for (int j = 0; j < 8; ++j) { v[j] = *(const f32x4*)(xr + 256 * j); ss += (v[j].x * v[j].x + v[j].y * v[j].y) + (v[j].z * v[j].z + v[j].w * v[j].w); }
        ss = wave_sum(ss); const float rstd = 1.0f / sqrtf(ss * (1.0f / 2048.0f) + EPSN);
        float* orow = out + (size_t)r * DM + 4 * lane;
#pragma unroll
        for (int j = 0; j < 8; ++j) *(f32x4*)(orow + 256 * j) = v[j] * rstd * *(const f32x4*)(gain + 256 * j + 4 * lane);
    }
}
__device__ __forceinline__ void da_attn_phase(char* ldsg, int tid, int vcu, int G, const bf16* Q, const bf16* K, const bf16* V, float* OF, bool need_ctx) {
    const int nlat = 1024, total = nlat + (need_ctx ? 64 : 0);
#pragma unroll 1
    for (int u = vcu; u < total; u += G) {
        int head, qb; if (u < nlat) { head = u >> 4; qb = 1 + (u & 15); } else { head = u - nlat; qb = 0; }
        const int b = head >> 5, h = (head >> 2) & 7, m = (head >> 1) & 1, vh = head & 1;
        const size_t rb = (size_t)b * TB;
        const bf16* Qb = Q + (rb + (size_t)qb * 256) * DM + h * 256 + m * 128;
        const bf16* Kh = K + rb * DM + h * 256 + m * 128;
        const bf16* Vh = V + rb * DM + h * 256 + vh * 128;
        float* Ob = OF + (rb + (size_t)qb * 256) * 4096 + (h * 2 + m) * 256 + vh * 128;
        att::attn_dense_body<DM, DM, 4096>(tid, Qb, Kh, Vh, Ob, qb == 0 ? CTXL : TB, ldsg);
        __syncthreads();
    }
}
__device__ __forceinline__ void da_combine_phase(int lane, int gw, int NGW, const float* OF, bf16* DAO, const float* lamv, const float* subg, float lambda_init, bool need_ctx) {
    float sa = lamv[lane] * lamv[128 + lane] + lamv[64 + lane] * lamv[192 + lane], sb = lamv[256 + lane] * lamv[384 + lane] + lamv[320 + lane] * lamv[448 + lane];
    sa = wave_sum(sa); sb = wave_sum(sb);
    const float lam = expf(sa) - expf(sb) + lambda_init, post = 1.0f - lambda_init;
    const f32x4 g4 = *(const f32x4*)(subg + 4 * lane) * post;
    for (int r = gw; r < MALL; r += NGW) {
        const int i = r % TB; if (!need_ctx && i < CTXL) continue;
        const float* orow = OF + (size_t)r * 4096 + 4 * lane; bf16* drow = DAO + (size_t)r * DM + 4 * lane;
#pragma unroll
        for (int h = 0; h < 8; ++h) {
            const f32x4 o1 = *(const f32x4*)(orow + h * 512), o2 = *(const f32x4*)(orow + h * 512 + 256); const f32x4 o = o1 - o2 * lam;
            float ss = (o.x * o.x + o.y * o.y) + (o.z * o.z + o.w * o.w); ss = wave_sum(ss);
            const float rstd = 1.0f / sqrtf(ss * (1.0f / 256.0f) + EPSN); const f32x4 y = o * rstd * g4;
            v2u w; w.x = pg8::cvt_pk_bf16(y.x, y.y); w.y = pg8::cvt_pk_bf16(y.z, y.w); *(v2u*)(drow + h * 256) = w;
        }
    }
}
__device__ __forceinline__ void sg_phase(LAS unsigned char* lds, int tid, int lane, int wave, int vcu, int G, const bf16* U, const bf16* V, const float* VSS,
                                         const float* w_s, const float* b_s, const float* v_gain, bf16* Gout) {
    LAS bf16* vL = (LAS bf16*)lds;
    LAS bf16* wL = (LAS bf16*)(lds + 33280);
    LAS float* rs = (LAS float*)(lds + 68096);
    const int l15 = lane & 15, l4 = lane >> 4;
    for (int unit = vcu; unit < 68 * 16; unit += G) {
        const int ci = unit >> 4, g = unit & 15, row0 = ci * 128;
        LDS_BARRIER();
        if (tid < 128) { const float* p = VSS + (size_t)(row0 + tid) * 32; float s = 0.f;
#pragma unroll
            for (int k = 0; k < 32; ++k) s += p[k];
            rs[tid] = 1.0f / sqrtf(s * (1.0f / 2048.0f) + EPSN); }
        { const int q = tid >> 2, c0 = (tid & 3) * 32; const v4u* src = (const v4u*)(V + (size_t)(row0 + q) * DM + g * 128 + c0); LAS unsigned* d = (LAS unsigned*)(vL + q * 130 + c0);
#pragma unroll
          for (int k = 0; k < 4; ++k) { const v4u x = src[k]; d[4 * k] = x.x; d[4 * k + 1] = x.y; d[4 * k + 2] = x.z; d[4 * k + 3] = x.w; } }
        LDS_BARRIER();
        { const int p = tid >> 2, q0 = (tid & 3) * 32; const float* src = w_s + ((size_t)g * 128 + p) * 128 + q0;
#pragma unroll
          for (int k = 0; k < 4; ++k) { const f32x4 a = *(const f32x4*)(src + 8 * k), b = *(const f32x4*)(src + 8 * k + 4); const LAS float* r8 = rs + q0 + 8 * k;
              const f32x4 ra = *(const LAS f32x4*)r8, rb = *(const LAS f32x4*)(r8 + 4);
              *(LAS v4u*)(wL + p * 136 + q0 + 8 * k) = pg8::pack8(a * ra, b * rb); } }
        LDS_BARRIER();
        bf16x8 aF[4];
#pragma unroll
        for (int kk = 0; kk < 4; ++kk) { const LAS bf16* s = vL + (32 * kk + 8 * l4) * 130 + 16 * wave + l15;
#pragma unroll
            for (int jj = 0; jj < 8; ++jj) aF[kk][jj] = (short)s[jj * 130]; }
        f32x4 acc[8];
#pragma unroll
        for (int pt = 0; pt < 8; ++pt) { acc[pt] = (f32x4){0.f, 0.f, 0.f, 0.f};
#pragma unroll
            for (int kk = 0; kk < 4; ++kk) { const bf16x8 bF = *(const LAS bf16x8*)(wL + (16 * pt + l15) * 136 + 32 * kk + 8 * l4); acc[pt] = mfma16(aF[kk], bF, acc[pt]); } }
        const int col = g * 128 + 16 * wave + 4 * l4; const f32x4 gn = *(const f32x4*)(v_gain + col);
#pragma unroll
        for (int pt = 0; pt < 8; ++pt) { const int p = 16 * pt + l15; const float bs = b_s[g * 128 + p]; const size_t off = (size_t)(row0 + p) * DM + col;
            const v2u uu = *(const v2u*)(U + off); const f32x4 sv = gn * acc[pt] + bs;
            v2u o; o.x = pg8::cvt_pk_bf16(bf_lo(uu.x) * sv.x, bf_hi(uu.x) * sv.y); o.y = pg8::cvt_pk_bf16(bf_lo(uu.y) * sv.z, bf_hi(uu.y) * sv.w); *(v2u*)(Gout + off) = o; }
    }
    __syncthreads();
}
__device__ __forceinline__ void ret_intra_phase(LAS unsigned char* lds, int tid, int lane, int wave, int vcu, int G, const bf16* Q, const bf16* K, const bf16* V, float* OI, const float* decay) {
    LAS bf16* PL = (LAS bf16*)lds;
    LAS bf16* vL = (LAS bf16*)(lds + 34816);
    const int l15 = lane & 15, l4 = lane >> 4;
    for (int unit = vcu; unit < 68 * 8; unit += G) {
        const int bc = unit >> 3, h = unit & 7, row0 = bc * 128;
        const float lgf = -expf(decay[h]) * 1.4426950408889634f, lgb = -expf(decay[8 + h]) * 1.4426950408889634f;
        LDS_BARRIER();
        { bf16x8 qF[8]; const bf16* qp = Q + (size_t)(row0 + 16 * wave + l15) * DM + h * 256 + 8 * l4;
#pragma unroll
          for (int kk = 0; kk < 8; ++kk) qF[kk] = *(const bf16x8*)(qp + 32 * kk);
          const int i = 16 * wave + l15;
#pragma unroll 2
          for (int jt = 0; jt < 8; ++jt) { const bf16* kp = K + (size_t)(row0 + 16 * jt + l15) * DM + h * 256 + 8 * l4; f32x4 acc = {0.f, 0.f, 0.f, 0.f};
#pragma unroll
              for (int kk = 0; kk < 8; ++kk) { const bf16x8 kF = *(const bf16x8*)(kp + 32 * kk); acc = mfma16(kF, qF[kk], acc); }
              float pv[4];
#pragma unroll
              for (int r = 0; r < 4; ++r) { const int j = 16 * jt + 4 * l4 + r; const int dd = i - j;
                  const float w = (dd > 0) ? __builtin_amdgcn_exp2f(lgf * (float)dd) : (dd < 0) ? __builtin_amdgcn_exp2f(lgb * (float)(-dd)) : 2.0f; pv[r] = acc[r] * w; }
              v2u o; o.x = pg8::cvt_pk_bf16(pv[0], pv[1]); o.y = pg8::cvt_pk_bf16(pv[2], pv[3]); *(LAS v2u*)(PL + i * 136 + 16 * jt + 4 * l4) = o; } }
        for (int ec = 0; ec < 4; ++ec) {
            LDS_BARRIER();
            { const int q = tid >> 2, c0 = (tid & 3) * 32; const v4u* src = (const v4u*)(V + (size_t)(row0 + q) * 4096 + h * 512 + ec * 128 + c0); LAS unsigned* d = (LAS unsigned*)(vL + q * 130 + c0);
#pragma unroll
              for (int k = 0; k < 4; ++k) { const v4u x = src[k]; d[4 * k] = x.x; d[4 * k + 1] = x.y; d[4 * k + 2] = x.z; d[4 * k + 3] = x.w; } }
            LDS_BARRIER();
            bf16x8 aF[4];
#pragma unroll
            for (int kk = 0; kk < 4; ++kk) { const LAS bf16* s = vL + (32 * kk + 8 * l4) * 130 + 16 * wave + l15;
#pragma unroll
                for (int jj = 0; jj < 8; ++jj) aF[kk][jj] = (short)s[jj * 130]; }
#pragma unroll
            for (int it = 0; it < 8; ++it) { f32x4 acc = {0.f, 0.f, 0.f, 0.f};
#pragma unroll
                for (int kk = 0; kk < 4; ++kk) { const bf16x8 bF = *(const LAS bf16x8*)(PL + (16 * it + l15) * 136 + 32 * kk + 8 * l4); acc = mfma16(aF[kk], bF, acc); }
                *(f32x4*)(OI + (size_t)(row0 + 16 * it + l15) * 4096 + h * 512 + ec * 128 + 16 * wave + 4 * l4) = acc; }
        }
    }
    __syncthreads();
}
__device__ __forceinline__ int ret_chunk_of(int dir, int step) { return (dir == 0) ? step : (step < 2 ? 1 - step : 35 - step); }
#define RCH(dir_, step_) (probe ? ((step_) & 1) : ret_chunk_of((dir_), (step_)))
struct RsRegs { bf16x8 q[8]; };
__device__ __forceinline__ void ret_scan_phase(LAS unsigned char* lds, int tid, int lane, int wave, int vcu, int G, const bf16* Q, const bf16* K, const bf16* V, float* ORf, float* ORb, const float* decay, const int probe = 0) {
    LAS unsigned char* KL = lds;
    LAS unsigned char* VL = lds + 65536;
    LAS bf16* SB = (LAS bf16*)(lds + 65536 + 9216);
    const int l15 = lane & 15, l4 = lane >> 4;
    const int tj = tid >> 2, tc = tid & 3, ti = 16 * wave + l15;
    const int tq = l15 >> 2, tp = l15 & 3;
    int klw[8];
#pragma unroll
    for (int k = 0; k < 8; ++k) klw[k] = (tc >> 1) * 32768 + imgb_off(tj, (tc & 1) * 8 + k);
    int klr[2][2], vlr[2][2];
#pragma unroll
    for (int a = 0; a < 2; ++a)
#pragma unroll
        for (int t = 0; t < 2; ++t) { const int dt = 2 * wave + a;
            klr[a][t] = (dt >> 3) * 32768 + imgb_off(8 * l4 + 4 * t + tq, 2 * (dt & 7) + (tp >> 1)) + 8 * (tp & 1);
            vlr[a][t] = (8 * l4 + 4 * t + tq) * 72 + (16 * a + 4 * tp) * 2; }
    for (int unit = vcu; unit < 256; unit += G) {
        const int b = unit >> 7, h = (unit >> 4) & 7, s = unit & 15;
#pragma unroll 1
        for (int dir = 0; dir < 2; ++dir) {
            const float lg2 = -expf(decay[dir * 8 + h]) * 1.4426950408889634f; const float gC = __builtin_amdgcn_exp2f(lg2 * 128.0f);
            const float zeta = __builtin_amdgcn_exp2f(lg2 * (float)((dir == 0) ? (127 - tj) : tj));
            const float xi = __builtin_amdgcn_exp2f(lg2 * (float)((dir == 0) ? (ti + 1) : (128 - ti)));
            f32x4 Sr[2][2];
#pragma unroll
            for (int a = 0; a < 2; ++a)
#pragma unroll
                for (int e = 0; e < 2; ++e) Sr[a][e] = (f32x4){0.f, 0.f, 0.f, 0.f};
            RsRegs RA, RB; v4u pk[8], pv;
            float* ORd = (dir == 0) ? ORf : ORb;
#define RS_LOAD(R_, step_) do { const size_t r0_ = (size_t)(b * 34 + RCH(dir, (step_))) * 128; \
                const v4u* ks_ = (const v4u*)(K + (r0_ + tj) * DM + h * 256 + tc * 64); _Pragma("unroll") for (int k_ = 0; k_ < 8; ++k_) pk[k_] = ks_[k_]; \
                pv = *(const v4u*)(V + (r0_ + tj) * 4096 + h * 512 + s * 32 + tc * 8); \
                const bf16* qp_ = Q + (r0_ + ti) * DM + h * 256 + 8 * l4; _Pragma("unroll") for (int k_ = 0; k_ < 8; ++k_) R_.q[k_] = *(const bf16x8*)(qp_ + 32 * k_); } while (0)
#define RS_STEP(C_, N_, step_) do { \
                const size_t row0 = (size_t)(b * 34 + RCH(dir, (step_))) * 128; \
                LDS_BARRIER(); \
                _Pragma("unroll") for (int a = 0; a < 2; ++a) _Pragma("unroll") for (int e = 0; e < 2; ++e) { v2u o; o.x = pg8::cvt_pk_bf16(Sr[a][e][0], Sr[a][e][1]); o.y = pg8::cvt_pk_bf16(Sr[a][e][2], Sr[a][e][3]); \
                        *(LAS v2u*)(SB + (16 * e + l15) * 264 + 16 * (2 * wave + a) + 4 * l4) = o; } \
                { _Pragma("unroll") for (int k = 0; k < 8; ++k) *(LAS v4u*)(KL + klw[k]) = pk[k]; \
                  LAS v2u* dv = (LAS v2u*)(VL + tj * 72 + tc * 16); v2u w0, w1; \
                  w0.x = pg8::cvt_pk_bf16(bf_lo(pv.x) * zeta, bf_hi(pv.x) * zeta); w0.y = pg8::cvt_pk_bf16(bf_lo(pv.y) * zeta, bf_hi(pv.y) * zeta); \
                  w1.x = pg8::cvt_pk_bf16(bf_lo(pv.z) * zeta, bf_hi(pv.z) * zeta); w1.y = pg8::cvt_pk_bf16(bf_lo(pv.w) * zeta, bf_hi(pv.w) * zeta); dv[0] = w0; dv[1] = w1; } \
                if ((step_) + 1 < 34 && probe < 2) RS_LOAD(N_, (step_) + 1); \
                LDS_BARRIER(); \
                { f32x4 ac0 = {0.f, 0.f, 0.f, 0.f}, ac1 = ac0; \
                  _Pragma("unroll") for (int kh = 0; kh < 2; ++kh) { bf16x8 sF[2][4]; \
                    _Pragma("unroll") for (int et = 0; et < 2; ++et) _Pragma("unroll") for (int kk = 0; kk < 4; ++kk) sF[et][kk] = *(const LAS bf16x8*)(SB + (16 * et + l15) * 264 + 32 * (4 * kh + kk) + 8 * l4); \
                    _Pragma("unroll") for (int kk = 0; kk < 4; ++kk) { ac0 = mfma16(sF[0][kk], C_.q[4 * kh + kk], ac0); ac1 = mfma16(sF[1][kk], C_.q[4 * kh + kk], ac1); } } \
                  float* op = ORd + (row0 + ti) * 4096 + h * 512 + s * 32 + 4 * l4; \
                  *(f32x4*)op = ac0 * xi; *(f32x4*)(op + 16) = ac1 * xi; } \
                _Pragma("unroll") for (int a = 0; a < 2; ++a) _Pragma("unroll") for (int e = 0; e < 2; ++e) Sr[a][e] = Sr[a][e] * gC; \
                _Pragma("unroll") for (int kk = 0; kk < 4; ++kk) { bf16x8 kF[2], vF[2]; \
                    _Pragma("unroll") for (int a = 0; a < 2; ++a) kF[a] = cat8(lds_tr(KL + klr[a][0] + 8192 * kk), lds_tr(KL + klr[a][1] + 8192 * kk)); \
                    _Pragma("unroll") for (int e = 0; e < 2; ++e) vF[e] = cat8(lds_tr(VL + vlr[e][0] + 2304 * kk), lds_tr(VL + vlr[e][1] + 2304 * kk)); \
                  _Pragma("unroll") for (int a = 0; a < 2; ++a) _Pragma("unroll") for (int e = 0; e < 2; ++e) Sr[a][e] = mfma16(kF[a], vF[e], Sr[a][e]); } \
            } while (0)
            RS_LOAD(RA, 0); if (probe >= 2) { RS_LOAD(RB, 1); }
#pragma unroll 1
            for (int step = 0; step < 34; step += 2) { RS_STEP(RA, RB, step); RS_STEP(RB, RA, step + 1); }
#undef RS_STEP
#undef RS_LOAD
        }
    }
    __syncthreads();
}
__device__ __forceinline__ void ret_gate_phase(int lane, int gw, int NGW, const float* OI, const float* ORf, const float* ORb, const bf16* Gt, bf16* RO) {
    for (int r = gw; r < MALL; r += NGW) {
#pragma unroll
        for (int h = 0; h < 8; ++h) { const size_t off = (size_t)r * 4096 + h * 512 + 4 * lane;
            const f32x4 o0 = *(const f32x4*)(OI + off) + *(const f32x4*)(ORf + off) + *(const f32x4*)(ORb + off), o1 = *(const f32x4*)(OI + off + 256) + *(const f32x4*)(ORf + off + 256) + *(const f32x4*)(ORb + off + 256);
            float ss = (o0.x * o0.x + o0.y * o0.y) + (o0.z * o0.z + o0.w * o0.w) + (o1.x * o1.x + o1.y * o1.y) + (o1.z * o1.z + o1.w * o1.w); ss = wave_sum(ss);
            const float rstd = 1.0f / sqrtf(ss * (1.0f / 512.0f) + EPSN);
            const v2u g0 = *(const v2u*)(Gt + off), g1 = *(const v2u*)(Gt + off + 256);
            v2u w0, w1; w0.x = pg8::cvt_pk_bf16(bf_lo(g0.x) * o0.x * rstd, bf_hi(g0.x) * o0.y * rstd); w0.y = pg8::cvt_pk_bf16(bf_lo(g0.y) * o0.z * rstd, bf_hi(g0.y) * o0.w * rstd);
            w1.x = pg8::cvt_pk_bf16(bf_lo(g1.x) * o1.x * rstd, bf_hi(g1.x) * o1.y * rstd); w1.y = pg8::cvt_pk_bf16(bf_lo(g1.y) * o1.z * rstd, bf_hi(g1.y) * o1.w * rstd);
            *(v2u*)(RO + off) = w0; *(v2u*)(RO + off + 256) = w1; }
    }
}
template <class Epi> __device__ __forceinline__ void run_gemm(int tid, LAS unsigned char* lds, int G, const bf16* A, const bf16* Bt, int N, int K, bool skipctx, const Epi& E, int splitS = 0, int snt = 0) {
    pg8::Gemm g{A, Bt, MALL, N, K}; pg8::Order S; S.init((skipctx || splitS) ? 32 : 34, N / 256, G, (int)blockIdx.x, (skipctx || splitS) ? 1 : 0, K / 64, splitS, snt);
    pg8::gemm_phase<Epi, pg8::Order, true, true>(tid, lds, g, S, E);
}
constexpr int N_PHASES = 2 + 8 * DEPTH + 1;

__global__ void __launch_bounds__(512, 2) fwd_kernel(Args args) {
    extern __shared__ __attribute__((aligned(16))) unsigned char lds_raw[];
    LAS unsigned char* lds = (LAS unsigned char*)lds_raw;
    volatile LAS unsigned* MISC = (volatile LAS unsigned*)(lds + MISC_OFF);
    const int tid0 = threadIdx.x;
    const int G = gridDim.x; const int bx = blockIdx.x; const int vcu = (G % 8 == 0) ? (bx % 8) * (G / 8) + bx / 8 : bx;
    const int NGW = G * 8;
    unsigned char* ws0 = args.ws;
    if (tid0 < 32) MISC[tid0] = 0u;
    LAS unsigned long long* TBL = (LAS unsigned long long*)(lds + MISC_OFF + 256);
    if (tid0 == 0) {
#define TB_ST(i) TBL[i] = (unsigned long long)(uintptr_t)args.in[i];
        TB_ST(0) TB_ST(1) TB_ST(2) TB_ST(3) TB_ST(4) TB_ST(5) TB_ST(6) TB_ST(7) TB_ST(8) TB_ST(9) TB_ST(10) TB_ST(11) TB_ST(12) TB_ST(13) TB_ST(14) TB_ST(15) TB_ST(16) TB_ST(17) TB_ST(18) TB_ST(19) TB_ST(20) TB_ST(21) TB_ST(22) TB_ST(23) TB_ST(24) TB_ST(25)
#undef TB_ST
    }
    __syncthreads();
    const int lo = args.ph_lo, hi = args.ph_hi;
    XcdBarrier bar; bar.bar = (unsigned*)(ws0 + WS_CTL) + CW_BAR; bar.x = 0; bar.st = nullptr;
    if (hi - lo > 1) bar = xcd_barrier_post((unsigned*)(ws0 + WS_CTL) + CW_BAR, MISC + 8);
#ifndef PHMASK
#define PHMASK 0xFFFFFFFFu
#endif
#ifndef DBLMASK
#define DBLMASK 0u
#endif
#define PH_BEGIN(k, kb) if (((PHMASK >> (kb)) & 1u) && lo <= (k) && (k) < hi) { for (int rep_ = 0; rep_ < ((((DBLMASK) >> (kb)) & 1u) ? 2 : 1); ++rep_) { int tid = tid0; asm volatile("" : "+v"(tid)); const int lane = tid & 63, wave = __builtin_amdgcn_readfirstlane(tid >> 6); const int gw = vcu * 8 + wave; \
    size_t zo = 0; asm volatile("" : "+s"(zo)); unsigned char* ws = ws0 + zo; float* X = (float*)(ws + WS_X); bf16* HN = (bf16*)(ws + WS_HN); bf16* HID = (bf16*)(ws + WS_HID); const float* MOD = (const float*)(ws + WS_MOD); unsigned char* act = ws + WS_ACT; const float* modl = MOD + (size_t)layer * 3 * 12288; (void)X; (void)HN; (void)HID; (void)act; (void)modl; (void)lane; (void)gw;
#define PH_END(k)   } if ((k) + 1 < hi) xcd_barrier(bar); }

    int layer = 0;

    PH_BEGIN(0, 0) prologue_phase(TBL, ws, lds, tid, lane, wave, gw, NGW); PH_END(0)
    PH_BEGIN(1, 1) modreduce_phase(TBL, ws, vcu * 512 + tid, G * 512); PH_END(1)

#pragma unroll 1
    for (layer = 0; layer < DEPTH; ++layer) {
        const int kind = layer % 3, jj = layer / 3, pb = 2 + 8 * layer; const bool last = (layer == DEPTH - 1);
        PH_BEGIN(pb + 0, 2) norm_phase(lds, tid, lane, gw, NGW, X, HN, INP(I_NMG) + layer * DM, modl, 0, 2048, false, (const float*)(ws + WS_SLAB), layer > 0 ? 11 : 0, modl - 3 * 12288 + 2 * 12288 + 5 * 2048); PH_END(pb + 0)
        size_t mixAoff, mixWoff; int mixK;
        if (kind == 0) {
#define DA_PTRS bf16 *Qd = (bf16*)act, *Kd = (bf16*)(act + A34), *Vd = (bf16*)(act + 2 * A34); float* OF = (float*)(act + 3 * A34); bf16* DAO = (bf16*)(act + 7 * A34); (void)Qd; (void)Kd; (void)Vd; (void)OF; (void)DAO;
            PH_BEGIN(pb + 1, 3) { DA_PTRS pg8::EpiQkvDa E{Qd, Kd, Vd, (const float*)(ws + WS_RCDA), (const float*)(ws + WS_RSDA)};
                run_gemm(tid, lds, G, HN, (const bf16*)(ws + WS_WQKV + (size_t)jj * 24 * MiB), 6144, 2048, false, E); } PH_END(pb + 1)
            PH_BEGIN(pb + 2, 4) { DA_PTRS da_attn_phase((char*)lds_raw, tid, vcu, G, Qd, Kd, Vd, OF, !last); } PH_END(pb + 2)
            PH_BEGIN(pb + 3, 5) { DA_PTRS da_combine_phase(lane, gw, NGW, OF, DAO, INP(I_DALAM) + jj * 512, INP(I_DASUB) + jj * 256, 0.8f - 0.6f * expf(-0.3f * (float)layer), !last); } PH_END(pb + 3)
            mixAoff = WS_ACT + 7 * A34; mixWoff = WS_WODA + (size_t)jj * 8 * MiB; mixK = 2048;
        } else if (kind == 1) {
#define SG_PTRS bf16 *Ud = (bf16*)act, *Vd = (bf16*)(act + A34), *Gd = (bf16*)(act + 2 * A34); float* VSS = (float*)(ws + WS_VSS); (void)Ud; (void)Vd; (void)Gd; (void)VSS;
            PH_BEGIN(pb + 1, 6) { SG_PTRS pg8::EpiSgIn E{Ud, Vd, VSS}; run_gemm(tid, lds, G, HN, (const bf16*)(ws + WS_WSGI), 4096, 2048, false, E); } PH_END(pb + 1)
            PH_BEGIN(pb + 2, 7) { SG_PTRS sg_phase(lds, tid, lane, wave, vcu, G, Ud, Vd, VSS, INP(I_SGWS), INP(I_SGBS), INP(I_SGVG), Gd); } PH_END(pb + 2)
            mixAoff = WS_ACT + 2 * A34; mixWoff = WS_WSGO; mixK = 2048;
        } else {
#define RT_PTRS bf16 *Qd = (bf16*)act, *Kd = (bf16*)(act + A34), *Vd = (bf16*)(act + 2 * A34), *Gt = (bf16*)(act + 4 * A34); float *OI = (float*)(act + 6 * A34), *ORf = (float*)(act + 10 * A34), *ORb = (float*)(act + 16 * A34); bf16* RO = (bf16*)(act + 14 * A34); (void)Qd; (void)Kd; (void)Vd; (void)Gt; (void)OI; (void)ORf; (void)ORb; (void)RO;
            PH_BEGIN(pb + 1, 8) { RT_PTRS pg8::EpiRet E{Qd, Kd, Vd, Gt, (const float*)(ws + WS_RCRT), (const float*)(ws + WS_RSRT)}; run_gemm(tid, lds, G, HN, (const bf16*)(ws + WS_WRET), 12288, 2048, false, E); } PH_END(pb + 1)
            PH_BEGIN(pb + 2, 9) { RT_PTRS ret_scan_phase(lds, tid, lane, wave, vcu, G, Qd, Kd, Vd, ORf, ORb, INP(I_RDEC));
#if defined(SCANPROBE)
                             ret_scan_phase(lds, tid, lane, wave, vcu, G, Qd, Kd, Vd, (float*)HID, (float*)HID, INP(I_RDEC), SCANPROBE);
#endif
                             for (int rp2 = 0; rp2 < (((DBLMASK >> 15) & 1u) ? 2 : 1); ++rp2) ret_intra_phase(lds, tid, lane, wave, vcu, G, Qd, Kd, Vd, OI, INP(I_RDEC)); } PH_END(pb + 2)
            PH_BEGIN(pb + 3, 10) { RT_PTRS ret_gate_phase(lane, gw, NGW, OI, ORf, ORb, Gt, RO); } PH_END(pb + 3)
            mixAoff = WS_ACT + 14 * A34; mixWoff = WS_WRETO; mixK = 4096;
        }
        PH_BEGIN(pb + 4, 11) { pg8::EpiRes E{X, modl, 2 * 2048, (float*)(ws + WS_SLAB), rep_ == 0 ? 1.0f : 0.0f}; run_gemm(tid, lds, G, (const bf16*)(ws + mixAoff), (const bf16*)(ws + mixWoff), 2048, mixK, last, E, last ? 0 : 8, mixK / 512); } PH_END(pb + 4)
        PH_BEGIN(pb + 5, 2) norm_phase(lds, tid, lane, gw, NGW, X, HN, INP(I_NFG) + layer * DM, modl, 3 * 2048, 4 * 2048, last, (const float*)(ws + WS_SLAB), last ? 0 : 8, modl + 2 * 12288 + 2 * 2048); PH_END(pb + 5)
        PH_BEGIN(pb + 6, 12) { pg8::EpiSwiglu E{HID}; run_gemm(tid, lds, G, HN, (const bf16*)(ws + WS_WGU + (size_t)layer * 44 * MiB), 11264, 2048, last, E); } PH_END(pb + 6)
        PH_BEGIN(pb + 7, 13) { pg8::EpiRes E{X, modl, 5 * 2048, (float*)(ws + WS_SLAB), rep_ == 0 ? 1.0f : 0.0f}; run_gemm(tid, lds, G, HID, (const bf16*)(ws + WS_WD + (size_t)layer * 22 * MiB), 2048, FFH, last, E, last ? 0 : 11, 8); } PH_END(pb + 7)
    }
    PH_BEGIN(N_PHASES - 1, 14) final_norm_phase(lane, gw, NGW, X, args.out, INP(I_FNG)); PH_END(N_PHASES - 1)
#undef PH_BEGIN
#undef PH_END
}

#ifndef ONE_LAUNCH
#define ONE_LAUNCH 1
#endif
extern "C" void kernel_launch(void* const* d_in, const int* in_sizes, int n_in, void* d_out, int out_size, void* d_ws, size_t ws_size, hipStream_t stream) {
    static int grid = 0;
    if (grid == 0) {
        if (n_in != 26 || out_size != NB * SEQ * DM || ws_size < WS_END) { fprintf(stderr, "kernel_launch: unexpected shapes (n_in %d, out %d, ws %zu < %zu)\n", n_in, out_size, ws_size, (size_t)WS_END); grid = -1; return; }
        int dev = 0, cus = 0;
        if (hipGetDevice(&dev) != hipSuccess || hipDeviceGetAttribute(&cus, hipDeviceAttributeMultiprocessorCount, dev) != hipSuccess) { grid = -1; return; }
        if (hipFuncSetAttribute((const void*)fwd_kernel, hipFuncAttributeMaxDynamicSharedMemorySize, LDS_BYTES) != hipSuccess) { fprintf(stderr, "kernel_launch: hipFuncSetAttribute failed\n"); grid = -1; return; }
        grid = cus;
    }
    if (grid < 0) return;
    (void)hipMemsetAsync((char*)d_ws + WS_CTL, 0, CTL_ZERO_BYTES, stream);
    Args a{};
    for (int i = 0; i < 26; ++i) a.in[i] = (const float*)d_in[i];
    a.out = (float*)d_out; a.ws = (unsigned char*)d_ws;
#if ONE_LAUNCH
    a.ph_lo = 0; a.ph_hi = N_PHASES;
    hipLaunchKernelGGL(fwd_kernel, dim3(grid), dim3(512), LDS_BYTES, stream, a);
#else
    for (int p = 0; p < N_PHASES; ++p) {
        if (p == 2 + 8 * 1 + 3) continue;
        a.ph_lo = p; a.ph_hi = p + 1;
        hipLaunchKernelGGL(fwd_kernel, dim3(grid), dim3(512), LDS_BYTES, stream, a);
    }
#endif
}
```

Before: 6.176 ms.

## Restructure retention into state-materialization and fused output phases; coalesce SG loads

Replaces the retention scan (which wrote fp32 inter-chunk outputs ORf/ORb), the intra-chunk phase (fp32 OI) and the separate gate phase. The new state phase stores per-chunk recurrent states as bf16. The new output phase computes intra-chunk plus both directional inter-chunk contributions in registers, then applies the group RMS norm and gating before writing RO directly. This removes large fp32 intermediate round-trips through global memory, at the cost of a big state buffer and more register pressure. It also coalesces the SG-phase V/w_s loads and output stores through LDS, and pins the barrier XCD index in a scalar register.

```diff
diff --git a/kernel.hip b/kernel.hip
--- a/kernel.hip
+++ b/kernel.hip
@@ -524,8 +524,9 @@
         unsigned* bar = b.bar;
         __builtin_amdgcn_s_waitcnt(0);
         unsigned nloc = b.st[0], nx = b.st[1];
-        if (nloc == 0u) { xcd_barrier_complete(bar, b.x, nloc, nx); b.st[0] = nloc; b.st[1] = nx; }
-        const unsigned old = xb_add(&bar[XB_XSUB(b.x)], 1u);
+        unsigned bx_ = b.x; asm volatile("" : "+s"(bx_));
+        if (nloc == 0u) { xcd_barrier_complete(bar, bx_, nloc, nx); b.st[0] = nloc; b.st[1] = nx; }
+        const unsigned old = xb_add(&bar[XB_XSUB(bx_)], 1u);
         const unsigned gen = old / nloc;
         if (old + 1u == (gen + 1u) * nloc) {
             __builtin_amdgcn_fence(__ATOMIC_RELEASE, "agent");
@@ -535,10 +536,10 @@
             if (og + 1u == (tg + 1u) * nx) xb_add(&bar[XB_TOPGEN], 1u);
             else XB_SPIN(xb_ld(&bar[XB_TOPGEN]) == tg, bar);
             __builtin_amdgcn_fence(__ATOMIC_ACQUIRE, "agent");
-            xb_add(&bar[XB_XGEN(b.x)], 1u);
+            xb_add(&bar[XB_XGEN(bx_)], 1u);
             asm volatile("s_waitcnt vmcnt(0)" ::: "memory");
         } else {
-            XB_SPIN(xb_ld(&bar[XB_XGEN(b.x)]) == gen, bar);
+            XB_SPIN(xb_ld(&bar[XB_XGEN(bx_)]) == gen, bar);
             __builtin_amdgcn_fence(__ATOMIC_ACQUIRE, "agent");
             asm volatile("s_waitcnt vmcnt(0)" ::: "memory");
         }
@@ -775,15 +776,15 @@
 #pragma unroll
             for (int k = 0; k < 32; ++k) s += p[k];
             rs[tid] = 1.0f / sqrtf(s * (1.0f / 2048.0f) + EPSN); }
-        { const int q = tid >> 2, c0 = (tid & 3) * 32; const v4u* src = (const v4u*)(V + (size_t)(row0 + q) * DM + g * 128 + c0); LAS unsigned* d = (LAS unsigned*)(vL + q * 130 + c0);
-#pragma unroll
-          for (int k = 0; k < 4; ++k) { const v4u x = src[k]; d[4 * k] = x.x; d[4 * k + 1] = x.y; d[4 * k + 2] = x.z; d[4 * k + 3] = x.w; } }
+        { const bf16* src = V + (size_t)(row0 + (tid >> 4)) * DM + g * 128 + (tid & 15) * 8;
+#pragma unroll
+          for (int k = 0; k < 4; ++k) { const v4u x = *(const v4u*)(src + (size_t)(32 * k) * DM); LAS unsigned* d = (LAS unsigned*)(vL + ((tid >> 4) + 32 * k) * 130 + (tid & 15) * 8);
+              d[0] = x.x; d[1] = x.y; d[2] = x.z; d[3] = x.w; } }
         LDS_BARRIER();
-        { const int p = tid >> 2, q0 = (tid & 3) * 32; const float* src = w_s + ((size_t)g * 128 + p) * 128 + q0;
-#pragma unroll
-          for (int k = 0; k < 4; ++k) { const f32x4 a = *(const f32x4*)(src + 8 * k), b = *(const f32x4*)(src + 8 * k + 4); const LAS float* r8 = rs + q0 + 8 * k;
-              const f32x4 ra = *(const LAS f32x4*)r8, rb = *(const LAS f32x4*)(r8 + 4);
-              *(LAS v4u*)(wL + p * 136 + q0 + 8 * k) = pg8::pack8(a * ra, b * rb); } }
+        { const float* src = w_s + ((size_t)g * 128 + (tid >> 5)) * 128 + (tid & 31) * 4; const f32x4 r4 = *(const LAS f32x4*)(rs + (tid & 31) * 4);
+#pragma unroll
+          for (int k = 0; k < 8; ++k) { const f32x4 a = *(const f32x4*)(src + (size_t)(16 * k) * 128) * r4;
+              v2u o; o.x = pg8::cvt_pk_bf16(a.x, a.y); o.y = pg8::cvt_pk_bf16(a.z, a.w); *(LAS v2u*)(wL + ((tid >> 5) + 16 * k) * 136 + (tid & 31) * 4) = o; } }
         LDS_BARRIER();
         bf16x8 aF[4];
 #pragma unroll
@@ -796,27 +797,107 @@
 #pragma unroll
             for (int kk = 0; kk < 4; ++kk) { const bf16x8 bF = *(const LAS bf16x8*)(wL + (16 * pt + l15) * 136 + 32 * kk + 8 * l4); acc[pt] = mfma16(aF[kk], bF, acc[pt]); } }
         const int col = g * 128 + 16 * wave + 4 * l4; const f32x4 gn = *(const f32x4*)(v_gain + col);
-#pragma unroll
-        for (int pt = 0; pt < 8; ++pt) { const int p = 16 * pt + l15; const float bs = b_s[g * 128 + p]; const size_t off = (size_t)(row0 + p) * DM + col;
-            const v2u uu = *(const v2u*)(U + off); const f32x4 sv = gn * acc[pt] + bs;
-            v2u o; o.x = pg8::cvt_pk_bf16(bf_lo(uu.x) * sv.x, bf_hi(uu.x) * sv.y); o.y = pg8::cvt_pk_bf16(bf_lo(uu.y) * sv.z, bf_hi(uu.y) * sv.w); *(v2u*)(Gout + off) = o; }
+        LDS_BARRIER();
+        LAS float* OT = (LAS float*)lds;
+#pragma unroll
+        for (int pt = 0; pt < 8; ++pt) { const int p = 16 * pt + l15; const float bs = b_s[g * 128 + p]; *(LAS f32x4*)(OT + p * 132 + 16 * wave + 4 * l4) = gn * acc[pt] + bs; }
+        LDS_BARRIER();
+#pragma unroll
+        for (int k = 0; k < 4; ++k) { const int p = (tid >> 4) + 32 * k, ch = tid & 15; const size_t off = (size_t)(row0 + p) * DM + g * 128 + ch * 8;
+            const f32x4 y0 = *(const LAS f32x4*)(OT + p * 132 + ch * 8), y1 = *(const LAS f32x4*)(OT + p * 132 + ch * 8 + 4); const v4u uu = *(const v4u*)(U + off);
+            v4u o; o.x = pg8::cvt_pk_bf16(bf_lo(uu.x) * y0.x, bf_hi(uu.x) * y0.y); o.y = pg8::cvt_pk_bf16(bf_lo(uu.y) * y0.z, bf_hi(uu.y) * y0.w);
+            o.z = pg8::cvt_pk_bf16(bf_lo(uu.z) * y1.x, bf_hi(uu.z) * y1.y); o.w = pg8::cvt_pk_bf16(bf_lo(uu.w) * y1.z, bf_hi(uu.w) * y1.w); *(v4u*)(Gout + off) = o; }
     }
     __syncthreads();
 }
-__device__ __forceinline__ void ret_intra_phase(LAS unsigned char* lds, int tid, int lane, int wave, int vcu, int G, const bf16* Q, const bf16* K, const bf16* V, float* OI, const float* decay) {
+__device__ __forceinline__ int ret_chunk_of(int dir, int step) { return (dir == 0) ? step : (step < 2 ? 1 - step : 35 - step); }
+__device__ __forceinline__ void ret_state_phase(LAS unsigned char* lds, int tid, int lane, int wave, int vcu, int G, const bf16* K, const bf16* V, bf16* SBUF, const float* decay) {
+    LAS unsigned char* KL = lds;
+    LAS unsigned char* VL = lds + 65536;
+    LAS bf16* SL = (LAS bf16*)(lds + 65536 + 18432);
+    const int l15 = lane & 15, l4 = lane >> 4;
+    const int tq = l15 >> 2, tp = l15 & 3;
+    const int kch = tid & 31, krow0 = tid >> 5, vch = tid & 7, vrow0 = tid >> 3;
+    int klw[8];
+#pragma unroll
+    for (int k = 0; k < 8; ++k) klw[k] = (kch >> 4) * 32768 + imgb_off(krow0 + 16 * k, kch & 15);
+    int klr[2][2], vlr[2];
+#pragma unroll
+    for (int t = 0; t < 2; ++t) { vlr[t] = (8 * l4 + 4 * t + tq) * 144 + 8 * tp;
+#pragma unroll
+        for (int a = 0; a < 2; ++a) { const int dt = 2 * wave + a; klr[a][t] = (dt >> 3) * 32768 + imgb_off(8 * l4 + 4 * t + tq, 2 * (dt & 7) + (tp >> 1)) + 8 * (tp & 1); } }
+    for (int unit = vcu; unit < 256; unit += G) {
+        const int b = unit >> 7, h = (unit >> 4) & 7, dir = (unit >> 3) & 1, s = unit & 7;
+        const float lg2 = -expf(decay[dir * 8 + h]) * 1.4426950408889634f; const float gC = __builtin_amdgcn_exp2f(lg2 * 128.0f);
+        float zeta[2];
+#pragma unroll
+        for (int q = 0; q < 2; ++q) { const int j = vrow0 + 64 * q; zeta[q] = __builtin_amdgcn_exp2f(lg2 * (float)((dir == 0) ? (127 - j) : j)); }
+        f32x4 Sr[2][4];
+#pragma unroll
+        for (int a = 0; a < 2; ++a)
+#pragma unroll
+            for (int e = 0; e < 4; ++e) Sr[a][e] = (f32x4){0.f, 0.f, 0.f, 0.f};
+        bf16* sb0 = SBUF + ((size_t)((dir * 2 + b) * 8 + h) * 34) * (512 * 256) + (size_t)(64 * s + krow0) * 256 + kch * 8;
+        v4u pk[8], pv[2];
+#define RS_LOAD(step_) do { const size_t r0_ = (size_t)(b * 34 + ret_chunk_of(dir, (step_))) * 128; \
+            const bf16* ks_ = K + (r0_ + krow0) * DM + h * 256 + kch * 8; _Pragma("unroll") for (int k_ = 0; k_ < 8; ++k_) pk[k_] = *(const v4u*)(ks_ + (size_t)(16 * k_) * DM); \
+            const bf16* vs_ = V + (r0_ + vrow0) * 4096 + h * 512 + s * 64 + vch * 8; pv[0] = *(const v4u*)vs_; pv[1] = *(const v4u*)(vs_ + (size_t)64 * 4096); } while (0)
+        RS_LOAD(0);
+#pragma unroll 1
+        for (int step = 0; step < 34; ++step) {
+            const int c = ret_chunk_of(dir, step);
+            LDS_BARRIER();
+            { _Pragma("unroll") for (int k = 0; k < 8; ++k) *(LAS v4u*)(KL + klw[k]) = pk[k];
+#pragma unroll
+              for (int q = 0; q < 2; ++q) { const float z = zeta[q]; v4u w; w.x = pg8::cvt_pk_bf16(bf_lo(pv[q].x) * z, bf_hi(pv[q].x) * z); w.y = pg8::cvt_pk_bf16(bf_lo(pv[q].y) * z, bf_hi(pv[q].y) * z);
+                  w.z = pg8::cvt_pk_bf16(bf_lo(pv[q].z) * z, bf_hi(pv[q].z) * z); w.w = pg8::cvt_pk_bf16(bf_lo(pv[q].w) * z, bf_hi(pv[q].w) * z); *(LAS v4u*)(VL + (vrow0 + 64 * q) * 144 + vch * 16) = w; } }
+            if (step + 1 < 34) RS_LOAD(step + 1);
+#pragma unroll
+            for (int a = 0; a < 2; ++a)
+#pragma unroll
+                for (int e = 0; e < 4; ++e) { v2u o; o.x = pg8::cvt_pk_bf16(Sr[a][e][0], Sr[a][e][1]); o.y = pg8::cvt_pk_bf16(Sr[a][e][2], Sr[a][e][3]); *(LAS v2u*)(SL + (16 * e + l15) * 264 + 32 * wave + 16 * a + 4 * l4) = o; }
+            LDS_BARRIER();
+            { bf16* sp = sb0 + (size_t)c * (512 * 256);
+#pragma unroll
+              for (int k = 0; k < 4; ++k) *(v4u*)(sp + (size_t)(16 * k) * 256) = *(const LAS v4u*)(SL + (krow0 + 16 * k) * 264 + kch * 8); }
+#pragma unroll
+            for (int a = 0; a < 2; ++a)
+#pragma unroll
+                for (int e = 0; e < 4; ++e) Sr[a][e] = Sr[a][e] * gC;
+#pragma unroll
+            for (int kk = 0; kk < 4; ++kk) { bf16x8 kF[2], vF[4];
+#pragma unroll
+                for (int a = 0; a < 2; ++a) kF[a] = cat8(lds_tr(KL + klr[a][0] + 8192 * kk), lds_tr(KL + klr[a][1] + 8192 * kk));
+#pragma unroll
+                for (int e = 0; e < 4; ++e) vF[e] = cat8(lds_tr(VL + vlr[0] + 4608 * kk + 32 * e), lds_tr(VL + vlr[1] + 4608 * kk + 32 * e));
+#pragma unroll
+                for (int a = 0; a < 2; ++a)
+#pragma unroll
+                    for (int e = 0; e < 4; ++e) Sr[a][e] = mfma16(kF[a], vF[e], Sr[a][e]); }
+        }
+#undef RS_LOAD
+    }
+    __syncthreads();
+}
+__device__ __forceinline__ void ret_out_phase(LAS unsigned char* lds, int tid, int lane, int wave, int vcu, int G, const bf16* Q, const bf16* K, const bf16* V, const bf16* SBUF, const bf16* Gt, bf16* RO, const float* decay) {
     LAS bf16* PL = (LAS bf16*)lds;
-    LAS bf16* vL = (LAS bf16*)(lds + 34816);
-    const int l15 = lane & 15, l4 = lane >> 4;
+    LAS bf16* QL = (LAS bf16*)(lds + 34816);
+    LAS unsigned char* VT = lds + 102400;
+    LAS float* RED = (LAS float*)lds;
+    const int l15 = lane & 15, l4 = lane >> 4, tq = l15 >> 2, tp = l15 & 3;
+    int vtr[2];
+#pragma unroll
+    for (int t = 0; t < 2; ++t) vtr[t] = imgb_off(8 * l4 + 4 * t + tq, 2 * wave + (tp >> 1)) + 8 * (tp & 1);
     for (int unit = vcu; unit < 68 * 8; unit += G) {
-        const int bc = unit >> 3, h = unit & 7, row0 = bc * 128;
+        const int bc = unit >> 3, h = unit & 7, b = bc / 34, c = bc - b * 34; const size_t row0 = (size_t)bc * 128;
         const float lgf = -expf(decay[h]) * 1.4426950408889634f, lgb = -expf(decay[8 + h]) * 1.4426950408889634f;
         LDS_BARRIER();
-        { bf16x8 qF[8]; const bf16* qp = Q + (size_t)(row0 + 16 * wave + l15) * DM + h * 256 + 8 * l4;
+        { bf16x8 qF[8]; const bf16* qp = Q + (row0 + 16 * wave + l15) * DM + h * 256 + 8 * l4;
 #pragma unroll
           for (int kk = 0; kk < 8; ++kk) qF[kk] = *(const bf16x8*)(qp + 32 * kk);
           const int i = 16 * wave + l15;
-#pragma unroll 2
-          for (int jt = 0; jt < 8; ++jt) { const bf16* kp = K + (size_t)(row0 + 16 * jt + l15) * DM + h * 256 + 8 * l4; f32x4 acc = {0.f, 0.f, 0.f, 0.f};
+#pragma unroll 1
+          for (int jt = 0; jt < 8; ++jt) { const bf16* kp = K + (row0 + 16 * jt + l15) * DM + h * 256 + 8 * l4; f32x4 acc = {0.f, 0.f, 0.f, 0.f};
 #pragma unroll
               for (int kk = 0; kk < 8; ++kk) { const bf16x8 kF = *(const bf16x8*)(kp + 32 * kk); acc = mfma16(kF, qF[kk], acc); }
               float pv[4];
@@ -824,108 +905,73 @@
               for (int r = 0; r < 4; ++r) { const int j = 16 * jt + 4 * l4 + r; const int dd = i - j;
                   const float w = (dd > 0) ? __builtin_amdgcn_exp2f(lgf * (float)dd) : (dd < 0) ? __builtin_amdgcn_exp2f(lgb * (float)(-dd)) : 2.0f; pv[r] = acc[r] * w; }
               v2u o; o.x = pg8::cvt_pk_bf16(pv[0], pv[1]); o.y = pg8::cvt_pk_bf16(pv[2], pv[3]); *(LAS v2u*)(PL + i * 136 + 16 * jt + 4 * l4) = o; } }
+        f32x4 acc[4][8]; const f32x4 zero4 = {0.f, 0.f, 0.f, 0.f};
+#pragma unroll
         for (int ec = 0; ec < 4; ++ec) {
             LDS_BARRIER();
-            { const int q = tid >> 2, c0 = (tid & 3) * 32; const v4u* src = (const v4u*)(V + (size_t)(row0 + q) * 4096 + h * 512 + ec * 128 + c0); LAS unsigned* d = (LAS unsigned*)(vL + q * 130 + c0);
-#pragma unroll
-              for (int k = 0; k < 4; ++k) { const v4u x = src[k]; d[4 * k] = x.x; d[4 * k + 1] = x.y; d[4 * k + 2] = x.z; d[4 * k + 3] = x.w; } }
+            { const bf16* src = V + (row0 + (tid >> 4)) * 4096 + h * 512 + ec * 128 + (tid & 15) * 8;
+#pragma unroll
+              for (int k = 0; k < 4; ++k) *(LAS v4u*)(VT + imgb_off((tid >> 4) + 32 * k, tid & 15)) = *(const v4u*)(src + (size_t)(32 * k) * 4096); }
             LDS_BARRIER();
-            bf16x8 aF[4];
-#pragma unroll
-            for (int kk = 0; kk < 4; ++kk) { const LAS bf16* s = vL + (32 * kk + 8 * l4) * 130 + 16 * wave + l15;
-#pragma unroll
-                for (int jj = 0; jj < 8; ++jj) aF[kk][jj] = (short)s[jj * 130]; }
-#pragma unroll
-            for (int it = 0; it < 8; ++it) { f32x4 acc = {0.f, 0.f, 0.f, 0.f};
-#pragma unroll
-                for (int kk = 0; kk < 4; ++kk) { const bf16x8 bF = *(const LAS bf16x8*)(PL + (16 * it + l15) * 136 + 32 * kk + 8 * l4); acc = mfma16(aF[kk], bF, acc); }
-                *(f32x4*)(OI + (size_t)(row0 + 16 * it + l15) * 4096 + h * 512 + ec * 128 + 16 * wave + 4 * l4) = acc; }
-        }
-    }
-    __syncthreads();
-}
-__device__ __forceinline__ int ret_chunk_of(int dir, int step) { return (dir == 0) ? step : (step < 2 ? 1 - step : 35 - step); }
-#define RCH(dir_, step_) (probe ? ((step_) & 1) : ret_chunk_of((dir_), (step_)))
-struct RsRegs { bf16x8 q[8]; };
-__device__ __forceinline__ void ret_scan_phase(LAS unsigned char* lds, int tid, int lane, int wave, int vcu, int G, const bf16* Q, const bf16* K, const bf16* V, float* ORf, float* ORb, const float* decay, const int probe = 0) {
-    LAS unsigned char* KL = lds;
-    LAS unsigned char* VL = lds + 65536;
-    LAS bf16* SB = (LAS bf16*)(lds + 65536 + 9216);
-    const int l15 = lane & 15, l4 = lane >> 4;
-    const int tj = tid >> 2, tc = tid & 3, ti = 16 * wave + l15;
-    const int tq = l15 >> 2, tp = l15 & 3;
-    int klw[8];
-#pragma unroll
-    for (int k = 0; k < 8; ++k) klw[k] = (tc >> 1) * 32768 + imgb_off(tj, (tc & 1) * 8 + k);
-    int klr[2][2], vlr[2][2];
-#pragma unroll
-    for (int a = 0; a < 2; ++a)
-#pragma unroll
-        for (int t = 0; t < 2; ++t) { const int dt = 2 * wave + a;
-            klr[a][t] = (dt >> 3) * 32768 + imgb_off(8 * l4 + 4 * t + tq, 2 * (dt & 7) + (tp >> 1)) + 8 * (tp & 1);
-            vlr[a][t] = (8 * l4 + 4 * t + tq) * 72 + (16 * a + 4 * tp) * 2; }
-    for (int unit = vcu; unit < 256; unit += G) {
-        const int b = unit >> 7, h = (unit >> 4) & 7, s = unit & 15;
+#pragma unroll
+            for (int kk = 0; kk < 4; ++kk) { const bf16x8 aF = cat8(lds_tr(VT + vtr[0] + 8192 * kk), lds_tr(VT + vtr[1] + 8192 * kk));
+#pragma unroll
+                for (int it = 0; it < 8; ++it) { const bf16x8 bF = *(const LAS bf16x8*)(PL + (16 * it + l15) * 136 + 32 * kk + 8 * l4); acc[ec][it] = mfma16(aF, bF, kk == 0 ? zero4 : acc[ec][it]); } }
+        }
 #pragma unroll 1
         for (int dir = 0; dir < 2; ++dir) {
-            const float lg2 = -expf(decay[dir * 8 + h]) * 1.4426950408889634f; const float gC = __builtin_amdgcn_exp2f(lg2 * 128.0f);
-            const float zeta = __builtin_amdgcn_exp2f(lg2 * (float)((dir == 0) ? (127 - tj) : tj));
-            const float xi = __builtin_amdgcn_exp2f(lg2 * (float)((dir == 0) ? (ti + 1) : (128 - ti)));
-            f32x4 Sr[2][2];
-#pragma unroll
-            for (int a = 0; a < 2; ++a)
-#pragma unroll
-                for (int e = 0; e < 2; ++e) Sr[a][e] = (f32x4){0.f, 0.f, 0.f, 0.f};
-            RsRegs RA, RB; v4u pk[8], pv;
-            float* ORd = (dir == 0) ? ORf : ORb;
-#define RS_LOAD(R_, step_) do { const size_t r0_ = (size_t)(b * 34 + RCH(dir, (step_))) * 128; \
-                const v4u* ks_ = (const v4u*)(K + (r0_ + tj) * DM + h * 256 + tc * 64); _Pragma("unroll") for (int k_ = 0; k_ < 8; ++k_) pk[k_] = ks_[k_]; \
-                pv = *(const v4u*)(V + (r0_ + tj) * 4096 + h * 512 + s * 32 + tc * 8); \
-                const bf16* qp_ = Q + (r0_ + ti) * DM + h * 256 + 8 * l4; _Pragma("unroll") for (int k_ = 0; k_ < 8; ++k_) R_.q[k_] = *(const bf16x8*)(qp_ + 32 * k_); } while (0)
-#define RS_STEP(C_, N_, step_) do { \
-                const size_t row0 = (size_t)(b * 34 + RCH(dir, (step_))) * 128; \
-                LDS_BARRIER(); \
-                _Pragma("unroll") for (int a = 0; a < 2; ++a) _Pragma("unroll") for (int e = 0; e < 2; ++e) { v2u o; o.x = pg8::cvt_pk_bf16(Sr[a][e][0], Sr[a][e][1]); o.y = pg8::cvt_pk_bf16(Sr[a][e][2], Sr[a][e][3]); \
-                        *(LAS v2u*)(SB + (16 * e + l15) * 264 + 16 * (2 * wave + a) + 4 * l4) = o; } \
-                { _Pragma("unroll") for (int k = 0; k < 8; ++k) *(LAS v4u*)(KL + klw[k]) = pk[k]; \
-                  LAS v2u* dv = (LAS v2u*)(VL + tj * 72 + tc * 16); v2u w0, w1; \
-                  w0.x = pg8::cvt_pk_bf16(bf_lo(pv.x) * zeta, bf_hi(pv.x) * zeta); w0.y = pg8::cvt_pk_bf16(bf_lo(pv.y) * zeta, bf_hi(pv.y) * zeta); \
-                  w1.x = pg8::cvt_pk_bf16(bf_lo(pv.z) * zeta, bf_hi(pv.z) * zeta); w1.y = pg8::cvt_pk_bf16(bf_lo(pv.w) * zeta, bf_hi(pv.w) * zeta); dv[0] = w0; dv[1] = w1; } \
-                if ((step_) + 1 < 34 && probe < 2) RS_LOAD(N_, (step_) + 1); \
-                LDS_BARRIER(); \
-                { f32x4 ac0 = {0.f, 0.f, 0.f, 0.f}, ac1 = ac0; \
-                  _Pragma("unroll") for (int kh = 0; kh < 2; ++kh) { bf16x8 sF[2][4]; \
-                    _Pragma("unroll") for (int et = 0; et < 2; ++et) _Pragma("unroll") for (int kk = 0; kk < 4; ++kk) sF[et][kk] = *(const LAS bf16x8*)(SB + (16 * et + l15) * 264 + 32 * (4 * kh + kk) + 8 * l4); \
-                    _Pragma("unroll") for (int kk = 0; kk < 4; ++kk) { ac0 = mfma16(sF[0][kk], C_.q[4 * kh + kk], ac0); ac1 = mfma16(sF[1][kk], C_.q[4 * kh + kk], ac1); } } \
-                  float* op = ORd + (row0 + ti) * 4096 + h * 512 + s * 32 + 4 * l4; \
-                  *(f32x4*)op = ac0 * xi; *(f32x4*)(op + 16) = ac1 * xi; } \
-                _Pragma("unroll") for (int a = 0; a < 2; ++a) _Pragma("unroll") for (int e = 0; e < 2; ++e) Sr[a][e] = Sr[a][e] * gC; \
-                _Pragma("unroll") for (int kk = 0; kk < 4; ++kk) { bf16x8 kF[2], vF[2]; \
-                    _Pragma("unroll") for (int a = 0; a < 2; ++a) kF[a] = cat8(lds_tr(KL + klr[a][0] + 8192 * kk), lds_tr(KL + klr[a][1] + 8192 * kk)); \
-                    _Pragma("unroll") for (int e = 0; e < 2; ++e) vF[e] = cat8(lds_tr(VL + vlr[e][0] + 2304 * kk), lds_tr(VL + vlr[e][1] + 2304 * kk)); \
-                  _Pragma("unroll") for (int a = 0; a < 2; ++a) _Pragma("unroll") for (int e = 0; e < 2; ++e) Sr[a][e] = mfma16(kF[a], vF[e], Sr[a][e]); } \
-            } while (0)
-            RS_LOAD(RA, 0); if (probe >= 2) { RS_LOAD(RB, 1); }
+            const float lg = dir ? lgb : lgf;
+            LDS_BARRIER();
+            { const bf16* src = Q + (row0 + (tid >> 5)) * DM + h * 256 + (tid & 31) * 8;
+#pragma unroll 4
+              for (int k = 0; k < 8; ++k) { const int i = (tid >> 5) + 16 * k; const float xi = __builtin_amdgcn_exp2f(lg * (float)(dir ? (128 - i) : (i + 1)));
+                  const v4u x = *(const v4u*)(src + (size_t)(16 * k) * DM); v4u w; w.x = pg8::cvt_pk_bf16(bf_lo(x.x) * xi, bf_hi(x.x) * xi); w.y = pg8::cvt_pk_bf16(bf_lo(x.y) * xi, bf_hi(x.y) * xi);
+                  w.z = pg8::cvt_pk_bf16(bf_lo(x.z) * xi, bf_hi(x.z) * xi); w.w = pg8::cvt_pk_bf16(bf_lo(x.w) * xi, bf_hi(x.w) * xi); *(LAS v4u*)(QL + i * 264 + (tid & 31) * 8) = w; } }
+            LDS_BARRIER();
+            const bf16* sp = SBUF + ((size_t)((dir * 2 + b) * 8 + h) * 34 + c) * (512 * 256) + (size_t)(16 * wave + l15) * 256 + 8 * l4;
 #pragma unroll 1
-            for (int step = 0; step < 34; step += 2) { RS_STEP(RA, RB, step); RS_STEP(RB, RA, step + 1); }
-#undef RS_STEP
-#undef RS_LOAD
+            for (int kk = 0; kk < 8; ++kk) {
+#pragma unroll
+              for (int eh = 0; eh < 2; ++eh) { bf16x8 aS[2];
+#pragma unroll
+                for (int e2 = 0; e2 < 2; ++e2) aS[e2] = *(const bf16x8*)(sp + (size_t)(128 * (2 * eh + e2)) * 256 + 32 * kk);
+#pragma unroll
+                for (int ih = 0; ih < 2; ++ih) { bf16x8 bQ[4];
+#pragma unroll
+                    for (int i4 = 0; i4 < 4; ++i4) bQ[i4] = *(const LAS bf16x8*)(QL + (16 * (4 * ih + i4) + l15) * 264 + 32 * kk + 8 * l4);
+#pragma unroll
+                    for (int e2 = 0; e2 < 2; ++e2)
+#pragma unroll
+                        for (int i4 = 0; i4 < 4; ++i4) acc[2 * eh + e2][4 * ih + i4] = mfma16(aS[e2], bQ[i4], acc[2 * eh + e2][4 * ih + i4]); } } }
+        }
+        LDS_BARRIER();
+#pragma unroll
+        for (int it = 0; it < 8; ++it) { float ss = 0.f;
+#pragma unroll
+            for (int ec = 0; ec < 4; ++ec) { const f32x4 v = acc[ec][it]; ss += (v.x * v.x + v.y * v.y) + (v.z * v.z + v.w * v.w); }
+            ss += __shfl_xor(ss, 16); ss += __shfl_xor(ss, 32);
+            if (l4 == 0) RED[wave * 128 + 16 * it + l15] = ss; }
+        LDS_BARRIER();
+        LAS float* RSTD = RED + 1024;
+        if (tid < 128) { float ss = 0.f;
+#pragma unroll
+            for (int w = 0; w < 8; ++w) ss += RED[w * 128 + tid];
+            RSTD[tid] = 1.0f / sqrtf(ss * (1.0f / 512.0f) + EPSN); }
+        LAS float* OT = (LAS float*)(lds + 8192);
+#pragma unroll
+        for (int ec = 0; ec < 4; ++ec) {
+            LDS_BARRIER();
+#pragma unroll
+            for (int it = 0; it < 8; ++it) *(LAS f32x4*)(OT + (16 * it + l15) * 132 + 16 * wave + 4 * l4) = acc[ec][it] * RSTD[16 * it + l15];
+            LDS_BARRIER();
+#pragma unroll
+            for (int k = 0; k < 4; ++k) { const int i = (tid >> 4) + 32 * k, ch = tid & 15; const size_t off = (row0 + i) * 4096 + h * 512 + ec * 128 + ch * 8;
+                const f32x4 y0 = *(const LAS f32x4*)(OT + i * 132 + ch * 8), y1 = *(const LAS f32x4*)(OT + i * 132 + ch * 8 + 4); const v4u g = *(const v4u*)(Gt + off);
+                v4u o; o.x = pg8::cvt_pk_bf16(bf_lo(g.x) * y0.x, bf_hi(g.x) * y0.y); o.y = pg8::cvt_pk_bf16(bf_lo(g.y) * y0.z, bf_hi(g.y) * y0.w);
+                o.z = pg8::cvt_pk_bf16(bf_lo(g.z) * y1.x, bf_hi(g.z) * y1.y); o.w = pg8::cvt_pk_bf16(bf_lo(g.w) * y1.z, bf_hi(g.w) * y1.w); *(v4u*)(RO + off) = o; }
         }
     }
     __syncthreads();
-}
-__device__ __forceinline__ void ret_gate_phase(int lane, int gw, int NGW, const float* OI, const float* ORf, const float* ORb, const bf16* Gt, bf16* RO) {
-    for (int r = gw; r < MALL; r += NGW) {
-#pragma unroll
-        for (int h = 0; h < 8; ++h) { const size_t off = (size_t)r * 4096 + h * 512 + 4 * lane;
-            const f32x4 o0 = *(const f32x4*)(OI + off) + *(const f32x4*)(ORf + off) + *(const f32x4*)(ORb + off), o1 = *(const f32x4*)(OI + off + 256) + *(const f32x4*)(ORf + off + 256) + *(const f32x4*)(ORb + off + 256);
-            float ss = (o0.x * o0.x + o0.y * o0.y) + (o0.z * o0.z + o0.w * o0.w) + (o1.x * o1.x + o1.y * o1.y) + (o1.z * o1.z + o1.w * o1.w); ss = wave_sum(ss);
-            const float rstd = 1.0f / sqrtf(ss * (1.0f / 512.0f) + EPSN);
-            const v2u g0 = *(const v2u*)(Gt + off), g1 = *(const v2u*)(Gt + off + 256);
-            v2u w0, w1; w0.x = pg8::cvt_pk_bf16(bf_lo(g0.x) * o0.x * rstd, bf_hi(g0.x) * o0.y * rstd); w0.y = pg8::cvt_pk_bf16(bf_lo(g0.y) * o0.z * rstd, bf_hi(g0.y) * o0.w * rstd);
-            w1.x = pg8::cvt_pk_bf16(bf_lo(g1.x) * o1.x * rstd, bf_hi(g1.x) * o1.y * rstd); w1.y = pg8::cvt_pk_bf16(bf_lo(g1.y) * o1.z * rstd, bf_hi(g1.y) * o1.w * rstd);
-            *(v2u*)(RO + off) = w0; *(v2u*)(RO + off + 256) = w1; }
-    }
 }
 template <class Epi> __device__ __forceinline__ void run_gemm(int tid, LAS unsigned char* lds, int G, const bf16* A, const bf16* Bt, int N, int K, bool skipctx, const Epi& E, int splitS = 0, int snt = 0) {
     pg8::Gemm g{A, Bt, MALL, N, K}; pg8::Order S; S.init((skipctx || splitS) ? 32 : 34, N / 256, G, (int)blockIdx.x, (skipctx || splitS) ? 1 : 0, K / 64, splitS, snt);
@@ -985,14 +1031,10 @@
             PH_BEGIN(pb + 2, 7) { SG_PTRS sg_phase(lds, tid, lane, wave, vcu, G, Ud, Vd, VSS, INP(I_SGWS), INP(I_SGBS), INP(I_SGVG), Gd); } PH_END(pb + 2)
             mixAoff = WS_ACT + 2 * A34; mixWoff = WS_WSGO; mixK = 2048;
         } else {
-#define RT_PTRS bf16 *Qd = (bf16*)act, *Kd = (bf16*)(act + A34), *Vd = (bf16*)(act + 2 * A34), *Gt = (bf16*)(act + 4 * A34); float *OI = (float*)(act + 6 * A34), *ORf = (float*)(act + 10 * A34), *ORb = (float*)(act + 16 * A34); bf16* RO = (bf16*)(act + 14 * A34); (void)Qd; (void)Kd; (void)Vd; (void)Gt; (void)OI; (void)ORf; (void)ORb; (void)RO;
+#define RT_PTRS bf16 *Qd = (bf16*)act, *Kd = (bf16*)(act + A34), *Vd = (bf16*)(act + 2 * A34), *Gt = (bf16*)(act + 4 * A34), *SBUF = (bf16*)(act + 6 * A34), *RO = (bf16*)(act + 14 * A34); (void)Qd; (void)Kd; (void)Vd; (void)Gt; (void)SBUF; (void)RO;
             PH_BEGIN(pb + 1, 8) { RT_PTRS pg8::EpiRet E{Qd, Kd, Vd, Gt, (const float*)(ws + WS_RCRT), (const float*)(ws + WS_RSRT)}; run_gemm(tid, lds, G, HN, (const bf16*)(ws + WS_WRET), 12288, 2048, false, E); } PH_END(pb + 1)
-            PH_BEGIN(pb + 2, 9) { RT_PTRS ret_scan_phase(lds, tid, lane, wave, vcu, G, Qd, Kd, Vd, ORf, ORb, INP(I_RDEC));
-#if defined(SCANPROBE)
-                             ret_scan_phase(lds, tid, lane, wave, vcu, G, Qd, Kd, Vd, (float*)HID, (float*)HID, INP(I_RDEC), SCANPROBE);
-#endif
-                             for (int rp2 = 0; rp2 < (((DBLMASK >> 15) & 1u) ? 2 : 1); ++rp2) ret_intra_phase(lds, tid, lane, wave, vcu, G, Qd, Kd, Vd, OI, INP(I_RDEC)); } PH_END(pb + 2)
-            PH_BEGIN(pb + 3, 10) { RT_PTRS ret_gate_phase(lane, gw, NGW, OI, ORf, ORb, Gt, RO); } PH_END(pb + 3)
+            PH_BEGIN(pb + 2, 9) { RT_PTRS ret_state_phase(lds, tid, lane, wave, vcu, G, Kd, Vd, SBUF, INP(I_RDEC)); } PH_END(pb + 2)
+            PH_BEGIN(pb + 3, 10) { RT_PTRS ret_out_phase(lds, tid, lane, wave, vcu, G, Qd, Kd, Vd, SBUF, Gt, RO, INP(I_RDEC)); } PH_END(pb + 3)
             mixAoff = WS_ACT + 14 * A34; mixWoff = WS_WRETO; mixK = 4096;
         }
         PH_BEGIN(pb + 4, 11) { pg8::EpiRes E{X, modl, 2 * 2048, (float*)(ws + WS_SLAB), rep_ == 0 ? 1.0f : 0.0f}; run_gemm(tid, lds, G, (const bf16*)(ws + mixAoff), (const bf16*)(ws + mixWoff), 2048, mixK, last, E, last ? 0 : 8, mixK / 512); } PH_END(pb + 4)
```

Result: faster. 5.958 ms (-3.5%).
